# Kernel optimization log

Measured on AMD Instinct MI355X. Metric: run time of the kernel, lower is better.

## Reference

```python
"""One inference step of a hybrid streaming encoder (Hymba-style parallel head groups), DEPTH layers.

Trunk: input LayerNorm, then per layer
  combined input projection -> [multi-scale causal pooling group (512 ch) | mLSTM matrix-memory group (4 heads x 128)]
  -> concat -> output projection -> x = LN(alpha*x + mix)   (DeepNorm post-LN)
  -> SwiGLU FFN -> x = LN(alpha*x + ffn)

Inputs:
  x_prompt      (BATCH, SEQ, D_MODEL)          first SEQ frames of BATCH new streams, positions 0..SEQ-1
  x_sample      (DEC_BATCH, DEC_SEQ, D_MODEL)  next frames of DEC_BATCH running streams, positions PAST_LEN..
  state_pool    (DEPTH, DEC_BATCH, POOL_HIST, POOL_WIDTH)          last POOL_HIST pooling-input rows
  state_mlstm_C (DEPTH, DEC_BATCH, MLSTM_HEADS, HEAD_DIM, HEAD_DIM) stabilised matrix memory (key x value)
  state_mlstm_n (DEPTH, DEC_BATCH, MLSTM_HEADS, HEAD_DIM)           stabilised normaliser
  state_mlstm_m (DEPTH, DEC_BATCH, MLSTM_HEADS)                     running-max stabiliser
  followed by the weights.
Returns (y_prompt, y_sample, pool_prompt, C_prompt, n_prompt, m_prompt, pool_sample, C_sample, n_sample, m_sample):
  y_prompt (BATCH, SEQ, D_MODEL); y_sample (DEC_BATCH, DEC_SEQ, D_MODEL);
  pool_* (DEPTH, B, POOL_HIST, POOL_WIDTH); C_* (DEPTH, B, H, HEAD_DIM, HEAD_DIM); n_* (DEPTH, B, H, HEAD_DIM); m_* (DEPTH, B, H)
  with B = BATCH for the prompt group and B = DEC_BATCH for the sample group.
"""
import jax, jax.numpy as jnp
from jax import lax
import numpy as np

D_MODEL = 1024
BATCH = 8
SEQ = 8192
DEPTH = 1
DEC_BATCH = 32
DEC_SEQ = 32
PAST_LEN = 1024

CHUNK = 64
MIX_WIDTH = D_MODEL
POOL_WIDTH = MIX_WIDTH // 2
POOL_WINDOWS = (2, 4, 8, 16)
POOL_GROUPS = len(POOL_WINDOWS)
POOL_GROUP_WIDTH = POOL_WIDTH // POOL_GROUPS
POOL_HIST = max(POOL_WINDOWS) - 1
MLSTM_WIDTH = MIX_WIDTH - POOL_WIDTH
MLSTM_HEADS = 4
HEAD_DIM = MLSTM_WIDTH // MLSTM_HEADS
D_FF = -(-8 * D_MODEL // (3 * 256)) * 256
IN_COLS = POOL_WIDTH + 4 * MLSTM_WIDTH + 2 * MLSTM_HEADS
SPLITS = [int(s) for s in np.cumsum([POOL_WIDTH, MLSTM_WIDTH, MLSTM_WIDTH, MLSTM_WIDTH, MLSTM_WIDTH, MLSTM_HEADS])]
ALPHA = (2.0 * DEPTH) ** 0.25
BETA = (8.0 * DEPTH) ** -0.25
LN_EPS = 1e-5


def layer_norm(x, g, b):
    xf = x.astype(jnp.float32)
    mu = jnp.mean(xf, axis=-1, keepdims=True)
    var = jnp.mean(jnp.square(xf - mu), axis=-1, keepdims=True)
    y = (xf - mu) * lax.rsqrt(var + LN_EPS) * g.astype(jnp.float32) + b.astype(jnp.float32)
    return y.astype(x.dtype)


def pool_mixer(u, hist, pos0, w_pool, pool_scale):
    T = u.shape[1]
    ext = jnp.concatenate([hist.astype(u.dtype), u], axis=1)
    extf = ext.astype(jnp.float32)
    cs = jnp.pad(jnp.cumsum(extf, axis=1), ((0, 0), (1, 0), (0, 0)))
    end = cs[:, POOL_HIST + 1:POOL_HIST + 1 + T]
    idx = pos0 + jnp.arange(T) + 1
    outs = []
    for g, w in enumerate(POOL_WINDOWS):
        ch = slice(g * POOL_GROUP_WIDTH, (g + 1) * POOL_GROUP_WIDTH)
        start = cs[:, POOL_HIST + 1 - w:POOL_HIST + 1 - w + T, ch]
        cnt = jnp.minimum(idx, w).astype(jnp.float32)[None, :, None]
        outs.append((end[..., ch] - start) / cnt - extf[:, POOL_HIST:, ch])
    d = jnp.stack(outs, axis=2)
    p = jnp.einsum('btgc,gcd->btgd', d, w_pool.astype(jnp.float32)).reshape(u.shape)
    p = p * pool_scale.astype(jnp.float32)
    return p.astype(u.dtype), ext[:, -POOL_HIST:]


def mlstm_chunk(carry, inp):
    C, n, m = carry
    q, k, v, ig, logf = inp
    L = q.shape[2]
    b = jnp.cumsum(logf, axis=-1)
    m_t = b + jnp.maximum(m[..., None], lax.cummax(ig - b, axis=2))
    dec = jnp.exp(b + m[..., None] - m_t)
    causal = jnp.tril(jnp.ones((L, L), dtype=bool))
    log_d = b[..., :, None] - b[..., None, :] + ig[..., None, :] - m_t[..., :, None]
    dmat = jnp.exp(jnp.where(causal, log_d, -jnp.inf))
    s = jnp.einsum('bhtd,bhsd->bhts', q, k) * dmat
    num = dec[..., None] * jnp.einsum('bhtk,bhkv->bhtv', q, C) + jnp.einsum('bhts,bhsv->bhtv', s, v)
    den = dec * jnp.einsum('bhtk,bhk->bht', q, n) + jnp.sum(s, axis=-1)
    h = num / jnp.maximum(jnp.abs(den), jnp.exp(-m_t))[..., None]
    m_new = m_t[..., -1]
    w_state = jnp.exp(b[..., -1] + m - m_new)
    w_row = jnp.exp(b[..., -1:] - b + ig - m_new[..., None])
    C_new = w_state[..., None, None] * C + jnp.einsum('bhs,bhsk,bhsv->bhkv', w_row, k, v)
    n_new = w_state[..., None] * n + jnp.einsum('bhs,bhsk->bhk', w_row, k)
    return (C_new, n_new, m_new), h


def mlstm_mixer(q, k, v, o, ig, fg, C0, n0, m0, norm_g):
    B, T, _ = q.shape
    L = min(T, CHUNK)
    nc = T // L
    f32 = jnp.float32

    def heads(a):
        return a.reshape(B, nc, L, MLSTM_HEADS, HEAD_DIM).transpose(1, 0, 3, 2, 4).astype(f32)

    def gates(a):
        return a.reshape(B, nc, L, MLSTM_HEADS).transpose(1, 0, 3, 2).astype(f32)

    xs = (heads(q), heads(k) * (HEAD_DIM ** -0.5), heads(v), gates(ig), jax.nn.log_sigmoid(gates(fg)))
    carry, hs = lax.scan(mlstm_chunk, (C0.astype(f32), n0.astype(f32), m0.astype(f32)), xs)
    h = hs.transpose(1, 0, 3, 2, 4).reshape(B, T, MLSTM_HEADS, HEAD_DIM)
    mu = jnp.mean(h, axis=-1, keepdims=True)
    var = jnp.mean(jnp.square(h - mu), axis=-1, keepdims=True)
    h = ((h - mu) * lax.rsqrt(var + LN_EPS)).reshape(B, T, MLSTM_WIDTH)
    h = h * norm_g.astype(f32) * jax.nn.sigmoid(o.astype(f32))
    return h.astype(q.dtype), carry


def trunk_layer(x, pool_hist, C0, n0, m0, pos0, w_in, b_in, w_pool, pool_scale, mlstm_norm_g, w_out,
                ln1_g, ln1_b, w_gate, w_up, w_down, ln2_g, ln2_b):
    proj = x @ w_in + b_in
    u, q, k, v, o, ig, fg = jnp.split(proj, SPLITS, axis=-1)
    p_out, pool_new = pool_mixer(u, pool_hist, pos0, w_pool, pool_scale)
    m_out, (C, n, m) = mlstm_mixer(q, k, v, o, ig, fg, C0, n0, m0, mlstm_norm_g)
    mix = jnp.concatenate([p_out, m_out], axis=-1) @ w_out
    h = layer_norm(ALPHA * x + mix, ln1_g, ln1_b)
    ff = (jax.nn.silu(h @ w_gate) * (h @ w_up)) @ w_down
    y = layer_norm(ALPHA * h + ff, ln2_g, ln2_b)
    dt = x.dtype
    return y, (pool_new.astype(dt), C.astype(dt), n.astype(dt), m.astype(dt))


def setup_inputs(seed: int = 0) -> dict:
    key = jax.random.key(seed)
    ks = jax.random.split(key, 24)
    f32 = jnp.float32

    def nrm(k, shape, s):
        return jax.random.normal(k, shape, f32) * s

    x_prompt = nrm(ks[0], (BATCH, SEQ, D_MODEL), 1.0)
    x_sample = nrm(ks[1], (DEC_BATCH, DEC_SEQ, D_MODEL), 1.0)
    state_pool = nrm(ks[2], (DEPTH, DEC_BATCH, POOL_HIST, POOL_WIDTH), 1.0)
    state_mlstm_C = nrm(ks[3], (DEPTH, DEC_BATCH, MLSTM_HEADS, HEAD_DIM, HEAD_DIM), 0.3)
    state_mlstm_n = nrm(ks[4], (DEPTH, DEC_BATCH, MLSTM_HEADS, HEAD_DIM), 0.3)
    state_mlstm_m = nrm(ks[5], (DEPTH, DEC_BATCH, MLSTM_HEADS), 1.0)
    ln_in_g = 1.0 + nrm(ks[6], (D_MODEL,), 0.02)
    ln_in_b = nrm(ks[7], (D_MODEL,), 0.01)
    col_scale = jnp.ones((IN_COLS,), f32).at[SPLITS[2]:SPLITS[3]].set(BETA)
    w_in = nrm(ks[8], (DEPTH, D_MODEL, IN_COLS), D_MODEL ** -0.5) * col_scale
    f_bias = jnp.concatenate([jnp.zeros((IN_COLS - MLSTM_HEADS,), f32), jnp.linspace(3.0, 6.0, MLSTM_HEADS)])
    b_in = nrm(ks[9], (DEPTH, IN_COLS), 0.01) + f_bias
    w_pool = nrm(ks[10], (DEPTH, POOL_GROUPS, POOL_GROUP_WIDTH, POOL_GROUP_WIDTH), POOL_GROUP_WIDTH ** -0.5)
    pool_scale = 1.0 + nrm(ks[11], (DEPTH, POOL_WIDTH), 0.02)
    mlstm_norm_g = 1.0 + nrm(ks[12], (DEPTH, MLSTM_WIDTH), 0.02)
    w_out = nrm(ks[13], (DEPTH, MIX_WIDTH, D_MODEL), BETA * MIX_WIDTH ** -0.5)
    ln1_g = 1.0 + nrm(ks[14], (DEPTH, D_MODEL), 0.02)
    ln1_b = nrm(ks[15], (DEPTH, D_MODEL), 0.01)
    w_gate = nrm(ks[16], (DEPTH, D_MODEL, D_FF), D_MODEL ** -0.5)
    w_up = nrm(ks[17], (DEPTH, D_MODEL, D_FF), D_MODEL ** -0.5)
    w_down = nrm(ks[18], (DEPTH, D_FF, D_MODEL), BETA * D_FF ** -0.5)
    ln2_g = 1.0 + nrm(ks[19], (DEPTH, D_MODEL), 0.02)
    ln2_b = nrm(ks[20], (DEPTH, D_MODEL), 0.01)
    return {'x_prompt': x_prompt, 'x_sample': x_sample, 'state_pool': state_pool,
            'state_mlstm_C': state_mlstm_C, 'state_mlstm_n': state_mlstm_n, 'state_mlstm_m': state_mlstm_m,
            'ln_in_g': ln_in_g, 'ln_in_b': ln_in_b, 'w_in': w_in, 'b_in': b_in, 'w_pool': w_pool,
            'pool_scale': pool_scale, 'mlstm_norm_g': mlstm_norm_g, 'w_out': w_out,
            'ln1_g': ln1_g, 'ln1_b': ln1_b, 'w_gate': w_gate, 'w_up': w_up, 'w_down': w_down,
            'ln2_g': ln2_g, 'ln2_b': ln2_b}


def reference(x_prompt, x_sample, state_pool, state_mlstm_C, state_mlstm_n, state_mlstm_m,
              ln_in_g, ln_in_b, w_in, b_in, w_pool, pool_scale, mlstm_norm_g, w_out,
              ln1_g, ln1_b, w_gate, w_up, w_down, ln2_g, ln2_b):
    dt = x_prompt.dtype
    bp = x_prompt.shape[0]
    hp = layer_norm(x_prompt, ln_in_g, ln_in_b)
    hs = layer_norm(x_sample, ln_in_g, ln_in_b)
    zero_pool = jnp.zeros((bp, POOL_HIST, POOL_WIDTH), dt)
    zero_C = jnp.zeros((bp, MLSTM_HEADS, HEAD_DIM, HEAD_DIM), dt)
    zero_n = jnp.zeros((bp, MLSTM_HEADS, HEAD_DIM), dt)
    zero_m = jnp.zeros((bp, MLSTM_HEADS), dt)
    acc_p = [[], [], [], []]
    acc_s = [[], [], [], []]
    for l in range(DEPTH):
        params = (w_in[l], b_in[l], w_pool[l], pool_scale[l], mlstm_norm_g[l], w_out[l],
                  ln1_g[l], ln1_b[l], w_gate[l], w_up[l], w_down[l], ln2_g[l], ln2_b[l])
        hp, st_p = trunk_layer(hp, zero_pool, zero_C, zero_n, zero_m, 0, *params)
        hs, st_s = trunk_layer(hs, state_pool[l], state_mlstm_C[l], state_mlstm_n[l], state_mlstm_m[l],
                               PAST_LEN, *params)
        for a, s in zip(acc_p, st_p):
            a.append(s)
        for a, s in zip(acc_s, st_s):
            a.append(s)
    pool_p, C_p, n_p, m_p = [jnp.stack(a) for a in acc_p]
    pool_s, C_s, n_s, m_s = [jnp.stack(a) for a in acc_s]
    return (hp, hs, pool_p, C_p, n_p, m_p, pool_s, C_s, n_s, m_s)
```

## Files before the change

kernel.hip:

```cpp
#include <hip/hip_runtime.h>
#include <hip/hip_cooperative_groups.h>
#include <cstdio>
namespace cg = cooperative_groups;
namespace pg8 {
#define PG8_LAS __attribute__((address_space(3)))
typedef unsigned short bf16_t;
typedef short bf16x8 __attribute__((ext_vector_type(8)));
typedef float f32x4 __attribute__((ext_vector_type(4)));
typedef unsigned u32x4 __attribute__((ext_vector_type(4)));
constexpr int BM = 256, BK = 64, HALF = 128, HTB = HALF * BK * 2  , STAGE_BYTES = 8 * HTB, NXCD = 8, WGM = 8;

__host__ __device__ __forceinline__ int lds_byte(int r, int c) { const int st = (r >> 4) * 2 + (c >> 5), rr = r & 15, cc = c & 31, ob = rr * 64 + cc * 2; return st * 1024 + (ob ^ (((ob >> 9) & 1) << 5)); }
__host__ __device__ __forceinline__ void stage_rc(int b, int& R, int& C) { const int st = b / 1024, sb = b % 1024, swz = sb ^ (((sb >> 9) & 1) << 5); R = (st >> 1) * 16 + swz / 64; C = (st & 1) * 32 + (swz % 64) / 2; }
__host__ __device__ __forceinline__ int perm32(int rho) { const int n = rho >> 4, i = rho & 15; return 8 * (i >> 2) + 4 * n + (i & 3); }

struct Unit { int pm, pn, kt0, nkt; };
struct Gemm { const bf16_t* A; const bf16_t* Bt; int M, N, K; };
struct StaticOrder {
    int nM, nN, nwg, G, c;
    __host__ __device__ void init(int M, int N, int G_, int c_) { nM = M / BM; nN = N / BM; nwg = nM * nN; G = G_; c = c_; }
    __host__ __device__ bool next(int i, Unit& u) const {
        const long L = (long)i * G + c; if (L >= nwg) return false;
        int wgid = (int)L; { const int q = nwg / NXCD, r = nwg % NXCD, xcd = wgid % NXCD, off = wgid / NXCD; wgid = (xcd < r ? xcd * (q + 1) : r * (q + 1) + (xcd - r) * q) + off; }
        const int nig = WGM * nN, gid = wgid / nig, fm = gid * WGM, gsz = (nM - fm) < WGM ? (nM - fm) : WGM;
        u.pm = fm + ((wgid % nig) % gsz); u.pn = (wgid % nig) / gsz; u.kt0 = 0; u.nkt = 0; return true;
    }
    __device__ __forceinline__ void a_ready(const Unit&) const {}
    __device__ __forceinline__ void done(const Unit&) const {}
};
__device__ __forceinline__ unsigned cvt_pk_bf16(float lo, float hi) { unsigned r; asm volatile("v_cvt_pk_bf16_f32 %0, %1, %2" : "=v"(r) : "v"(lo), "v"(hi)); return r; }
template <class Epi, class Sched>
__device__ __forceinline__ void gemm_phase(PG8_LAS unsigned char* lds, const Gemm g, const Sched& S, const Epi& E) {
    int tid_ = threadIdx.x; asm volatile("" : "+v"(tid_)); const int tid = tid_, wid = __builtin_amdgcn_readfirstlane(tid >> 6), lane = tid & 63, wr = wid >> 2, wc = wid & 3, fr = lane & 15, fq = lane >> 4;
    const int K = g.K;
    unsigned voffA[2], voffB[2];
#pragma unroll
    for (int i = 0; i < 2; ++i) { int R, C; stage_rc(tid * 16 + i * 8192, R, C); const int Rb = Epi::PERM ? ((R & ~31) + perm32(R & 31)) : R;
        voffA[i] = (unsigned)(R * K + C) * 2u; voffB[i] = (unsigned)(Rb * K + C) * 2u; }
    const size_t kstep = (size_t)(BK * 2);
    const size_t hstep = (size_t)HALF * K * 2;
    const size_t tstep = 2 * hstep;
    const unsigned ldsw = (unsigned)wid * 1024u;
    const int aoff = lds_byte(wr * 64 + fr, fq * 8), boff = lds_byte(wc * 32 + fr, fq * 8);
#define PG8_SA(b, h) (((b) * 2 + (h)) * HTB)
#define PG8_SB(b, h) ((4 + (b) * 2 + (h)) * HTB)
#define PG8_STAGE(bufoff, gbase, voff) do { _Pragma("unroll") for (int _i = 0; _i < 2; ++_i) \
        __builtin_amdgcn_global_load_lds((const unsigned*)((const char*)(gbase) + (voff)[_i]), (PG8_LAS unsigned*)(lds + (bufoff) + ldsw + _i * 8192), 16, 0, 0); } while (0)
#define PG8_LDA(dst, b, h) do { _Pragma("unroll") for (int m = 0; m < 4; ++m) _Pragma("unroll") for (int k = 0; k < 2; ++k) dst[m][k] = *(const PG8_LAS bf16x8*)(lds + PG8_SA(b, h) + aoff + m * 2048 + k * 1024); } while (0)
#define PG8_LDB(dst, b, h) do { _Pragma("unroll") for (int n = 0; n < 2; ++n) _Pragma("unroll") for (int k = 0; k < 2; ++k) dst[n][k] = *(const PG8_LAS bf16x8*)(lds + PG8_SB(b, h) + boff + n * 2048 + k * 1024); } while (0)
#define PG8_MMA(ai, bj, At, Bt) do { __builtin_amdgcn_s_setprio(1); _Pragma("unroll") for (int m = 0; m < 4; ++m) _Pragma("unroll") for (int n = 0; n < 2; ++n) _Pragma("unroll") for (int k = 0; k < 2; ++k) \
        acc[ai][bj][m][n] = __builtin_amdgcn_mfma_f32_16x16x32_bf16(Bt[n][k], At[m][k], acc[ai][bj][m][n], 0, 0, 0); __builtin_amdgcn_s_setprio(0); } while (0)
#define PG8_WAIT_V(n) asm volatile("s_waitcnt vmcnt(" #n ")" ::: "memory")
#define PG8_WAIT_L(n) asm volatile("s_waitcnt lgkmcnt(" #n ")" ::: "memory")
#define PG8_BAR __builtin_amdgcn_s_barrier()
#define PG8_SCHED __builtin_amdgcn_sched_barrier(0)
    Unit cur, nxt; int ui = 0;
    if (!S.next(0, cur)) return;
    f32x4 acc[2][2][4][2];
#pragma unroll
    for (int a = 0; a < 2; ++a)
#pragma unroll
        for (int b = 0; b < 2; ++b)
#pragma unroll
            for (int m = 0; m < 4; ++m)
#pragma unroll
                for (int n = 0; n < 2; ++n) acc[a][b][m][n] = (f32x4){0.f, 0.f, 0.f, 0.f};
    bf16x8 At[4][2], B0[2][2], B1[2][2];
    const char* cA = (const char*)g.A + (size_t)cur.pm * tstep + (size_t)cur.kt0 * kstep; const char* cB = (const char*)g.Bt + (size_t)cur.pn * tstep + (size_t)cur.kt0 * kstep;
    S.a_ready(cur);
    PG8_STAGE(PG8_SB(0, 0), cB, voffB); PG8_STAGE(PG8_SA(0, 0), cA, voffA); PG8_STAGE(PG8_SB(0, 1), cB + hstep, voffB); PG8_STAGE(PG8_SA(0, 1), cA + hstep, voffA);
    if (wr == 1) PG8_BAR;
    PG8_WAIT_V(4); PG8_BAR;
    PG8_STAGE(PG8_SB(1, 0), cB + kstep, voffB); PG8_STAGE(PG8_SA(1, 0), cA + kstep, voffA); PG8_STAGE(PG8_SB(1, 1), cB + hstep + kstep, voffB);
    PG8_WAIT_V(6); PG8_BAR;
    for (;;) {
        const bool has_next = S.next(ui + 1, nxt);
        const char* nA = has_next ? (const char*)g.A + (size_t)nxt.pm * tstep + (size_t)nxt.kt0 * kstep : cA; const char* nB = has_next ? (const char*)g.Bt + (size_t)nxt.pn * tstep + (size_t)nxt.kt0 * kstep : cB;
        const int nt = cur.nkt;
        for (int t = 0; t < nt; t += 2) {
            const bool last = (t == nt - 2);
            const char* a1 = cA + (size_t)(t + 1) * kstep;
            const char* a2 = last ? nA : cA + (size_t)(t + 2) * kstep; const char* b2 = last ? nB : cB + (size_t)(t + 2) * kstep;
            const char* a3 = a2 + kstep; const char* b3 = b2 + kstep;
            if (last && has_next) S.a_ready(nxt);
            PG8_LDB(B0, 0, 0); PG8_SCHED; PG8_LDA(At, 0, 0); PG8_STAGE(PG8_SA(1, 1), a1 + hstep, voffA);
            PG8_WAIT_L(8); PG8_BAR; PG8_WAIT_L(0); PG8_MMA(0, 0, At, B0); PG8_BAR; PG8_SCHED;
            PG8_LDB(B1, 0, 1); PG8_STAGE(PG8_SB(0, 0), b2, voffB);
            PG8_BAR; PG8_WAIT_L(0); PG8_MMA(0, 1, At, B1); PG8_BAR;
            PG8_LDA(At, 0, 1); PG8_STAGE(PG8_SA(0, 0), a2, voffA);
            PG8_BAR; PG8_WAIT_L(0); PG8_MMA(1, 0, At, B0); PG8_BAR; PG8_SCHED;
            PG8_STAGE(PG8_SB(0, 1), b2 + hstep, voffB);
            PG8_WAIT_V(6); PG8_BAR; PG8_MMA(1, 1, At, B1); PG8_BAR;
            PG8_LDB(B0, 1, 0); PG8_SCHED; PG8_LDA(At, 1, 0); PG8_STAGE(PG8_SA(0, 1), a2 + hstep, voffA);
            PG8_WAIT_L(8); PG8_BAR; PG8_WAIT_L(0); PG8_MMA(0, 0, At, B0); PG8_BAR; PG8_SCHED;
            PG8_LDB(B1, 1, 1); PG8_STAGE(PG8_SB(1, 0), b3, voffB);
            PG8_BAR; PG8_WAIT_L(0); PG8_MMA(0, 1, At, B1); PG8_BAR;
            PG8_LDA(At, 1, 1); PG8_STAGE(PG8_SA(1, 0), a3, voffA);
            PG8_BAR; PG8_WAIT_L(0); PG8_MMA(1, 0, At, B0); PG8_BAR; PG8_SCHED;
            PG8_STAGE(PG8_SB(1, 1), b3 + hstep, voffB);
            PG8_WAIT_V(6); PG8_BAR; PG8_MMA(1, 1, At, B1); PG8_BAR;
        }
        if constexpr (!Epi::AFTER_DRAIN) { E(acc, cur, wr, wc, fr, fq); S.done(cur); }
        if (!has_next) break;
#pragma unroll
        for (int a = 0; a < 2; ++a)
#pragma unroll
            for (int b = 0; b < 2; ++b)
#pragma unroll
                for (int m = 0; m < 4; ++m)
#pragma unroll
                    for (int n = 0; n < 2; ++n) acc[a][b][m][n] = (f32x4){0.f, 0.f, 0.f, 0.f};
        cur = nxt; cA = nA; cB = nB; ++ui;
    }
    PG8_WAIT_V(0);
    if (wr == 0) PG8_BAR;
    PG8_BAR;
    if constexpr (Epi::AFTER_DRAIN) { E.fused(acc, cur, wr, wc, fr, fq, lds, wid, lane); S.done(cur); }
#undef PG8_SA
#undef PG8_SB
#undef PG8_STAGE
#undef PG8_LDA
#undef PG8_LDB
#undef PG8_MMA
#undef PG8_WAIT_V
#undef PG8_WAIT_L
#undef PG8_BAR
#undef PG8_SCHED
}
}

using pg8::bf16_t; using pg8::bf16x8; using pg8::f32x4; using pg8::u32x4;
#define LAS __attribute__((address_space(3)))
typedef unsigned u32x2 __attribute__((ext_vector_type(2)));

constexpr int DM = 1024, NB = 8, SEQ = 8192, DB = 32, DS = 32;
constexpr int MP = NB * SEQ, MS = DB * DS, MT = MP + MS;
constexpr int NPROJ = 2560, INCOLS = 2568, DFF = 2816;
constexpr int SCN = 16;
constexpr float ALPHA = 1.189207115002721f, KSCALE = 0.08838834764831845f, LN_EPS = 1e-5f;

constexpr size_t al256(size_t x) { return (x + 255) & ~(size_t)255; }
constexpr size_t WS_BAR = 0;
constexpr size_t WS_WIN = 16384;
constexpr size_t WS_WOUT = WS_WIN + al256((size_t)NPROJ * DM * 2);
constexpr size_t WS_WGU = WS_WOUT + al256((size_t)DM * DM * 2);
constexpr size_t WS_WDN = WS_WGU + al256((size_t)2 * DFF * DM * 2);
constexpr size_t WS_WPOOL = WS_WDN + al256((size_t)DM * DFF * 2);
constexpr size_t WS_BIAS = WS_WPOOL + al256((size_t)4 * 128 * 128 * 2);
constexpr size_t WS_GATES = WS_BIAS + al256((size_t)NPROJ * 4);
constexpr size_t WS_MTAB = WS_GATES + al256((size_t)MT * 8 * 4);
constexpr size_t WS_BTAB = WS_MTAB + al256((size_t)32 * 132 * 4);
constexpr size_t WS_GTAB = WS_BTAB + al256((size_t)32 * 128 * 4);
constexpr size_t WS_DST = WS_GTAB + al256((size_t)MT * 4 * 16);
constexpr size_t WS_DN = WS_DST + al256((size_t)224 * 16384 * 4);
constexpr size_t WS_H0 = WS_DN + al256((size_t)224 * 128 * 4);
constexpr size_t WS_PROJ = WS_H0 + al256((size_t)MT * DM * 2);
constexpr size_t WS_MIX = WS_PROJ + al256((size_t)MT * NPROJ * 2);
constexpr size_t WS_END = WS_MIX + al256((size_t)MT * DM * 2);
constexpr size_t WS_SLAB = WS_END;
constexpr size_t WS_END2 = WS_SLAB + (size_t)11 * 1024 * 1024 * 4;
constexpr size_t WS_R2 = WS_END2;
constexpr size_t WS_END3 = WS_R2 + al256((size_t)MT * DM * 2);
constexpr size_t WS_R1 = WS_PROJ;
constexpr size_t WS_ACT = WS_PROJ;
static_assert((size_t)MT * DFF * 2 <= WS_END - WS_PROJ, "act does not fit");

constexpr size_t O_Y = 0;
constexpr size_t O_POOLP = (size_t)MT * DM;
constexpr size_t O_CP = O_POOLP + (size_t)NB * 15 * 512;
constexpr size_t O_NP = O_CP + (size_t)NB * 4 * 16384;
constexpr size_t O_MP = O_NP + (size_t)NB * 4 * 128;
constexpr size_t O_POOLS = O_MP + (size_t)NB * 4;
constexpr size_t O_CS = O_POOLS + (size_t)DB * 15 * 512;
constexpr size_t O_NS = O_CS + (size_t)DB * 4 * 16384;
constexpr size_t O_MS = O_NS + (size_t)DB * 4 * 128;
constexpr size_t O_END = O_MS + (size_t)DB * 4;

struct Params { const float* in[21]; float* out; unsigned char* ws; };

__device__ __forceinline__ int fresh_tid() { int t = threadIdx.x; asm volatile("" : "+v"(t)); return t; }
__device__ __forceinline__ float bf2f(unsigned x) { return __uint_as_float(x << 16); }
__device__ __forceinline__ float bflo(unsigned w) { return __uint_as_float(w << 16); }
__device__ __forceinline__ float bfhi(unsigned w) { return __uint_as_float(w & 0xffff0000u); }
__device__ __forceinline__ unsigned pk2(float lo, float hi) { return pg8::cvt_pk_bf16(lo, hi); }
__device__ __forceinline__ float wave_sum(float v) {
#pragma unroll
    for (int o = 32; o; o >>= 1) v += __shfl_xor(v, o);
    return v; }
__device__ __forceinline__ float wave_max(float v) {
#pragma unroll
    for (int o = 32; o; o >>= 1) v = fmaxf(v, __shfl_xor(v, o));
    return v; }
__device__ __forceinline__ float scan_sum(float x, int lane) {
#pragma unroll
    for (int o = 1; o < 64; o <<= 1) { const float y = __shfl_up(x, o); if (lane >= o) x += y; }
    return x; }
__device__ __forceinline__ float scan_max(float x, int lane) {
#pragma unroll
    for (int o = 1; o < 64; o <<= 1) { const float y = __shfl_up(x, o); if (lane >= o) x = fmaxf(x, y); }
    return x; }
__device__ __forceinline__ float logsigmoid(float x) { return fminf(x, 0.f) - log1pf(expf(-fabsf(x))); }
__device__ __forceinline__ bf16x8 ldfrag(LAS const unsigned char* base, int row, int strideB, int kbyte) { return *(LAS const bf16x8*)(base + row * strideB + kbyte); }
#define LDS_BARRIER() do { asm volatile("s_waitcnt lgkmcnt(0)" ::: "memory"); __builtin_amdgcn_s_barrier(); asm volatile("" ::: "memory"); } while (0)
#define MFMA16(a, b, c) __builtin_amdgcn_mfma_f32_16x16x32_bf16((a), (b), (c), 0, 0, 0)

#define XB_TMO      128
#define XB_XCNT(j)  (256  + 64 * (j))
#define XB_XSUB(j)  (1280 + 64 * (j))
#define XB_XGEN(j)  (2304 + 64 * (j))
#define XB_TOP      3328
#define XB_TOPGEN   3392
#define XCD_BAR_WORDS 3456
#define XB_SPIN_CAP (1u << 18)
__device__ __forceinline__ unsigned xb_ld(unsigned* p)              { return __hip_atomic_load(p, __ATOMIC_RELAXED, __HIP_MEMORY_SCOPE_AGENT); }
__device__ __forceinline__ unsigned xb_add(unsigned* p, unsigned v) { return __hip_atomic_fetch_add(p, v, __ATOMIC_RELAXED, __HIP_MEMORY_SCOPE_AGENT); }
__device__ __forceinline__ unsigned xb_xcc_id() { return (unsigned)__builtin_amdgcn_s_getreg((3 << 11) | 20) & 0xFu; }
#define XB_SPIN(cond, bar) do { unsigned _sp = 0; while (cond) { __builtin_amdgcn_s_sleep(1); \
    if ((++_sp & 255u) == 0u) { if (xb_ld(&(bar)[XB_TMO])) break; if (_sp > XB_SPIN_CAP) { atomicAdd(&(bar)[XB_TMO], 1u); break; } } } } while (0)

struct XcdBarrier {
    unsigned* bar; unsigned x;
    volatile LAS unsigned* st;
};

__device__ __forceinline__ XcdBarrier xcd_barrier_post(unsigned* bar, volatile LAS unsigned* st) {
    XcdBarrier b; b.bar = bar; b.x = xb_xcc_id(); b.st = st;
    if (threadIdx.x == 0) (void)xb_add(&bar[XB_XCNT(b.x)], 1u);
    return b;
}
__device__ __forceinline__ void xcd_barrier_complete(unsigned* bar, unsigned x, unsigned& nloc, unsigned& nx) {
    const unsigned G = gridDim.x * gridDim.y * gridDim.z;
    unsigned sum, cnt, mine, sp = 0u;
    for (;;) {
        sum = 0u; cnt = 0u; mine = 0u;
#pragma unroll
        for (unsigned j = 0; j < 16; ++j) { const unsigned c = xb_ld(&bar[XB_XCNT(j)]); sum += c; cnt += (c > 0u) ? 1u : 0u; mine = (j == x) ? c : mine; }
        if (sum == G) break;
        __builtin_amdgcn_s_sleep(1);
        if ((++sp & 255u) == 0u) { if (xb_ld(&bar[XB_TMO])) break; if (sp > XB_SPIN_CAP) { atomicAdd(&bar[XB_TMO], 1u); break; } }
    }
    nloc = mine > 0u ? mine : 1u; nx = cnt > 0u ? cnt : 1u;
}

__device__ __forceinline__ void xcd_barrier(const XcdBarrier& b) {
    asm volatile("s_waitcnt vmcnt(0)" ::: "memory");
    __syncthreads();
    if (threadIdx.x == 0) {
        unsigned* bar = b.bar;
        __builtin_amdgcn_s_waitcnt(0);
        unsigned nloc = b.st[0], nx = b.st[1];
        if (nloc == 0u) { xcd_barrier_complete(bar, b.x, nloc, nx); b.st[0] = nloc; b.st[1] = nx; }
        const unsigned old = xb_add(&bar[XB_XSUB(b.x)], 1u);
        const unsigned gen = old / nloc;
        if (old + 1u == (gen + 1u) * nloc) {
            __builtin_amdgcn_fence(__ATOMIC_RELEASE, "agent");
            asm volatile("s_waitcnt vmcnt(0)" ::: "memory");
            const unsigned og = xb_add(&bar[XB_TOP], 1u);
            const unsigned tg = og / nx;
            if (og + 1u == (tg + 1u) * nx) xb_add(&bar[XB_TOPGEN], 1u);
            else XB_SPIN(xb_ld(&bar[XB_TOPGEN]) == tg, bar);
            __builtin_amdgcn_fence(__ATOMIC_ACQUIRE, "agent");
            xb_add(&bar[XB_XGEN(b.x)], 1u);
            asm volatile("s_waitcnt vmcnt(0)" ::: "memory");
        } else {
            XB_SPIN(xb_ld(&bar[XB_XGEN(b.x)]) == gen, bar);
            __builtin_amdgcn_fence(__ATOMIC_ACQUIRE, "agent");
            asm volatile("s_waitcnt vmcnt(0)" ::: "memory");
        }
    }
    __syncthreads();
}

struct SplitOrder {
    int nN, nP, S, nkt, G, c;
    __device__ __forceinline__ void init(int N, int Ktiles, int S_, int G_, int c_) { nN = N / 256; nP = 256 * nN; S = S_; nkt = Ktiles; G = G_; c = c_; }
    __device__ __forceinline__ bool next(int i, pg8::Unit& u) const {
        const long L = (long)i * G + c;
        if (L >= nP + 4 * nN * S) return false;
        int pm, pn, k0 = 0, kn = nkt;
        if (L < nP) { int wgid = (int)L; { const int q = nP / 8, xcd = wgid % 8, off = wgid / 8; wgid = xcd * q + off; }
            const int nig = 8 * nN, gid = wgid / nig, fm = gid * 8; pm = fm + ((wgid % nig) % 8); pn = (wgid % nig) / 8; }
        else { const int j = (int)(L - nP), su = j / S, sl = j - su * S; pm = 256 + su / nN; pn = su % nN; kn = nkt / S; k0 = sl * kn; }
        u.pm = pm; u.pn = pn; u.kt0 = k0; u.nkt = kn; return true;
    }
    __device__ __forceinline__ void a_ready(const pg8::Unit&) const {}
    __device__ __forceinline__ void done(const pg8::Unit&) const {}
};

struct EpiBf16B {
    static constexpr bool PERM = true, AFTER_DRAIN = false;
    bf16_t* O; int ldc; const float* bias;
    __device__ __forceinline__ void operator()(const f32x4 (&acc)[2][2][4][2], const pg8::Unit& u, int wr, int wc, int fr, int fq) const {
        const int row0 = u.pm * 256 + wr * 64 + fr, col0 = u.pn * 256 + wc * 32 + 8 * fq;
        f32x4 bv[2][2];
#pragma unroll
        for (int bj = 0; bj < 2; ++bj)
#pragma unroll
            for (int n = 0; n < 2; ++n) bv[bj][n] = *(const f32x4*)(bias + col0 + bj * 128 + 4 * n);
#pragma unroll
        for (int ai = 0; ai < 2; ++ai)
#pragma unroll
            for (int m = 0; m < 4; ++m) { bf16_t* rowp = O + (size_t)(row0 + ai * 128 + m * 16) * ldc + col0;
#pragma unroll
                for (int bj = 0; bj < 2; ++bj) { const f32x4 v0 = acc[ai][bj][m][0] + bv[bj][0], v1 = acc[ai][bj][m][1] + bv[bj][1];
                    u32x4 w; w.x = pk2(v0[0], v0[1]); w.y = pk2(v0[2], v0[3]); w.z = pk2(v1[0], v1[1]); w.w = pk2(v1[2], v1[3]);
                    *(u32x4*)(rowp + bj * 128) = w; } }
    }
};
struct EpiRes {
    static constexpr bool PERM = true, AFTER_DRAIN = false;
    const bf16_t* base; bf16_t* out; float* slab; int nkt_full;
    __device__ __forceinline__ void operator()(const f32x4 (&acc)[2][2][4][2], const pg8::Unit& u, int wr, int wc, int fr, int fq) const {
        const int row0 = u.pm * 256 + wr * 64 + fr, col0 = u.pn * 256 + wc * 32 + 8 * fq;
        if (u.nkt != nkt_full) {
            float* sp = slab + (size_t)(u.kt0 / u.nkt) * (1024 * 1024) + (size_t)(row0 - MP) * DM + col0;
#pragma unroll
            for (int ai = 0; ai < 2; ++ai)
#pragma unroll
                for (int m = 0; m < 4; ++m)
#pragma unroll
                    for (int bj = 0; bj < 2; ++bj)
#pragma unroll
                        for (int n = 0; n < 2; ++n) *(f32x4*)(sp + (size_t)(ai * 128 + m * 16) * DM + bj * 128 + 4 * n) = acc[ai][bj][m][n];
            return; }
#pragma unroll
        for (int ai = 0; ai < 2; ++ai)
#pragma unroll
            for (int m = 0; m < 4; ++m) { const size_t off = (size_t)(row0 + ai * 128 + m * 16) * DM + col0;
#pragma unroll
                for (int bj = 0; bj < 2; ++bj) { const u32x4 b = *(const u32x4*)(base + off + bj * 128); const f32x4 a0 = acc[ai][bj][m][0], a1 = acc[ai][bj][m][1];
                    u32x4 w; w.x = pk2(ALPHA * bflo(b.x) + a0[0], ALPHA * bfhi(b.x) + a0[1]); w.y = pk2(ALPHA * bflo(b.y) + a0[2], ALPHA * bfhi(b.y) + a0[3]);
                    w.z = pk2(ALPHA * bflo(b.z) + a1[0], ALPHA * bfhi(b.z) + a1[1]); w.w = pk2(ALPHA * bflo(b.w) + a1[2], ALPHA * bfhi(b.w) + a1[3]);
                    *(u32x4*)(out + off + bj * 128) = w; } }
    }
};
__device__ __forceinline__ float fsigmoid(float x) { return __builtin_amdgcn_rcpf(1.0f + __expf(-x)); }
__device__ __forceinline__ float swiglu(float g, float u) { return g * u * fsigmoid(g); }
struct EpiSwiglu {
    static constexpr bool PERM = true, AFTER_DRAIN = false;
    bf16_t* O;
    __device__ __forceinline__ void operator()(const f32x4 (&acc)[2][2][4][2], const pg8::Unit& u, int wr, int wc, int fr, int fq) const {
        const int row0 = u.pm * 256 + wr * 64 + fr, col0 = u.pn * 128 + wc * 32 + 8 * fq;
#pragma unroll
        for (int ai = 0; ai < 2; ++ai)
#pragma unroll
            for (int m = 0; m < 4; ++m) { bf16_t* rowp = O + (size_t)(row0 + ai * 128 + m * 16) * DFF + col0;
                const f32x4 g0 = acc[ai][0][m][0], g1 = acc[ai][0][m][1], u0 = acc[ai][1][m][0], u1 = acc[ai][1][m][1];
                u32x4 w; w.x = pk2(swiglu(g0[0], u0[0]), swiglu(g0[1], u0[1])); w.y = pk2(swiglu(g0[2], u0[2]), swiglu(g0[3], u0[3]));
                w.z = pk2(swiglu(g1[0], u1[0]), swiglu(g1[1], u1[1])); w.w = pk2(swiglu(g1[2], u1[2]), swiglu(g1[3], u1[3]));
                *(u32x4*)rowp = w; }
    }
};

constexpr int TR_TILES = 640 + 256 + 704 + 704 + 704 + 16;
struct TileDesc { const float* src; bf16_t* dst; int ld, K, mode, k0, n0; };
__device__ __forceinline__ TileDesc tile_desc(const Params& p, int t) {
    TileDesc d; unsigned char* ws = p.ws;
    if (t < 640) { d.src = p.in[8]; d.ld = INCOLS; d.K = DM; d.mode = 3; d.dst = (bf16_t*)(ws + WS_WIN); }
    else if (t < 896) { t -= 640; d.src = p.in[13]; d.ld = DM; d.K = DM; d.mode = 0; d.dst = (bf16_t*)(ws + WS_WOUT); }
    else if (t < 1600) { t -= 896; d.src = p.in[16]; d.ld = DFF; d.K = DM; d.mode = 1; d.dst = (bf16_t*)(ws + WS_WGU); }
    else if (t < 2304) { t -= 1600; d.src = p.in[17]; d.ld = DFF; d.K = DM; d.mode = 2; d.dst = (bf16_t*)(ws + WS_WGU); }
    else if (t < 3008) { t -= 2304; d.src = p.in[18]; d.ld = DM; d.K = DFF; d.mode = 0; d.dst = (bf16_t*)(ws + WS_WDN); }
    else { t -= 3008; const int g = t >> 2; t &= 3; d.src = p.in[10] + g * 16384; d.ld = 128; d.K = 128; d.mode = 0; d.dst = (bf16_t*)(ws + WS_WPOOL) + g * 16384; }
    const int nkt = d.K >> 6; d.k0 = (t % nkt) * 64; d.n0 = (t / nkt) * 64; return d;
}

__device__ __forceinline__ void phase0(const Params& p, LAS unsigned char* lds) {
    const int tid = fresh_tid(), lane = tid & 63, wave = tid >> 6, G = gridDim.x, bx = blockIdx.x;
    unsigned char* ws = p.ws;
    LAS float* T = (LAS float*)lds;
    {
        const int r = tid >> 3, cs = (tid & 7) * 8;
        int t = bx; float4 a = make_float4(0.f, 0.f, 0.f, 0.f), b = a; TileDesc d = tile_desc(p, t < TR_TILES ? t : 0);
        if (t < TR_TILES) { const float* s = d.src + (size_t)(d.k0 + r) * d.ld + d.n0 + cs; a = *(const float4*)s; b = *(const float4*)(s + 4); }
#pragma unroll 1
        for (; t < TR_TILES; t += G) {
            { LAS float* q = T + r * 65 + cs; q[0] = a.x; q[1] = a.y; q[2] = a.z; q[3] = a.w; q[4] = b.x; q[5] = b.y; q[6] = b.z; q[7] = b.w; }
            const TileDesc dn = tile_desc(p, t + G < TR_TILES ? t + G : 0);
            if (t + G < TR_TILES) { const float* s = dn.src + (size_t)(dn.k0 + r) * dn.ld + dn.n0 + cs; a = *(const float4*)s; b = *(const float4*)(s + 4); }
            LDS_BARRIER();
            { const int n = tid >> 3, ks = (tid & 7) * 8, gn = d.n0 + n; float v[8];
#pragma unroll
              for (int i = 0; i < 8; ++i) v[i] = T[(ks + i) * 65 + n];
              const float sc = (d.mode == 3 && gn >= 1024 && gn < 1536) ? KSCALE : 1.0f;
              const int drow = (d.mode == 1) ? 256 * (gn >> 7) + (gn & 127) : (d.mode == 2) ? 256 * (gn >> 7) + 128 + (gn & 127) : gn;
              u32x4 w; w.x = pk2(v[0] * sc, v[1] * sc); w.y = pk2(v[2] * sc, v[3] * sc); w.z = pk2(v[4] * sc, v[5] * sc); w.w = pk2(v[6] * sc, v[7] * sc);
              *(u32x4*)(d.dst + (size_t)drow * d.K + d.k0 + ks) = w; }
            LDS_BARRIER();
            d = dn;
        }
    }
    { float* bs = (float*)(ws + WS_BIAS); const float* b_in = p.in[9];
      for (int i = bx * 512 + tid; i < NPROJ; i += G * 512) bs[i] = b_in[i] * ((i >= 1024 && i < 1536) ? KSCALE : 1.0f); }
    f32x4 wlo[4][4], whi[4][4];
    { const float* w_in = p.in[8];
#pragma unroll
      for (int i = 0; i < 4; ++i)
#pragma unroll
          for (int e = 0; e < 4; ++e) { const float* wp = w_in + (size_t)(i * 256 + lane * 4 + e) * INCOLS + NPROJ; wlo[i][e] = *(const f32x4*)wp; whi[i][e] = *(const f32x4*)(wp + 4); } }
    const float* lg = p.in[6]; const float* lb = p.in[7]; const float* b_in = p.in[9];
    bf16_t* h0 = (bf16_t*)(ws + WS_H0); float* gates = (float*)(ws + WS_GATES);
    const float gb_perm = lane < 8 ? b_in[NPROJ + (((lane & 1) << 2) | (lane & 2) | ((lane >> 2) & 1))] : 0.f;
    int row = bx * 8 + wave; float4 v[4];
    if (row < MT) { const float* x = row < MP ? p.in[0] + (size_t)row * DM : p.in[1] + (size_t)(row - MP) * DM;
#pragma unroll
        for (int i = 0; i < 4; ++i) v[i] = *(const float4*)(x + i * 256 + lane * 4); }
#pragma unroll 1
    for (; row < MT; row += G * 8) {
        const int nrow = row + G * 8; float4 nv[4];
        if (nrow < MT) { const float* x = nrow < MP ? p.in[0] + (size_t)nrow * DM : p.in[1] + (size_t)(nrow - MP) * DM;
#pragma unroll
            for (int i = 0; i < 4; ++i) nv[i] = *(const float4*)(x + i * 256 + lane * 4); }
        else {
#pragma unroll
            for (int i = 0; i < 4; ++i) nv[i] = make_float4(0.f, 0.f, 0.f, 0.f); }
        float s = 0.f;
#pragma unroll
        for (int i = 0; i < 4; ++i) s += (v[i].x + v[i].y) + (v[i].z + v[i].w);
        const float mu = wave_sum(s) * (1.0f / DM);
        float q = 0.f;
#pragma unroll
        for (int i = 0; i < 4; ++i) { v[i].x -= mu; v[i].y -= mu; v[i].z -= mu; v[i].w -= mu; q += (v[i].x * v[i].x + v[i].y * v[i].y) + (v[i].z * v[i].z + v[i].w * v[i].w); }
        const float rstd = rsqrtf(wave_sum(q) * (1.0f / DM) + LN_EPS);
        f32x4 glo = (f32x4){0.f, 0.f, 0.f, 0.f}, ghi = glo;
#pragma unroll
        for (int i = 0; i < 4; ++i) { const int c = i * 256 + lane * 4; const float4 gg = *(const float4*)(lg + c), bb = *(const float4*)(lb + c);
            float4 y; y.x = v[i].x * rstd * gg.x + bb.x; y.y = v[i].y * rstd * gg.y + bb.y; y.z = v[i].z * rstd * gg.z + bb.z; y.w = v[i].w * rstd * gg.w + bb.w;
            u32x2 w; w.x = pk2(y.x, y.y); w.y = pk2(y.z, y.w); *(u32x2*)(h0 + (size_t)row * DM + c) = w;
            glo += y.x * wlo[i][0] + y.y * wlo[i][1] + y.z * wlo[i][2] + y.w * wlo[i][3];
            ghi += y.x * whi[i][0] + y.y * whi[i][1] + y.z * whi[i][2] + y.w * whi[i][3]; }
        { const bool b0 = lane & 1, b1 = lane & 2, b2 = lane & 4;
          f32x4 k4, s4;
#pragma unroll
          for (int j = 0; j < 4; ++j) { k4[j] = b0 ? ghi[j] : glo[j]; s4[j] = b0 ? glo[j] : ghi[j]; }
#pragma unroll
          for (int j = 0; j < 4; ++j) k4[j] += __shfl_xor(s4[j], 1);
          float k2a = b1 ? k4[2] : k4[0], k2b = b1 ? k4[3] : k4[1];
          k2a += __shfl_xor(b1 ? k4[0] : k4[2], 2); k2b += __shfl_xor(b1 ? k4[1] : k4[3], 2);
          float k1 = b2 ? k2b : k2a; k1 += __shfl_xor(b2 ? k2a : k2b, 4);
          k1 += __shfl_xor(k1, 8); k1 += __shfl_xor(k1, 16); k1 += __shfl_xor(k1, 32);
          const int gidx = ((lane & 1) << 2) | (lane & 2) | ((lane >> 2) & 1);
          if (lane < 8) gates[(size_t)row * 8 + gidx] = k1 + gb_perm; }
#pragma unroll
        for (int i = 0; i < 4; ++i) v[i] = nv[i];
    }
}

__device__ __forceinline__ void gate_scan(const Params& p, LAS unsigned char* lds) {
    const int tid = fresh_tid(), lane = tid & 63, wave = tid >> 6;
    const float* gates = (const float*)(p.ws + WS_GATES); float* mtab = (float*)(p.ws + WS_MTAB); float* btab = (float*)(p.ws + WS_BTAB);
    f32x4* gtab = (f32x4*)(p.ws + WS_GTAB);
    LAS float* sA = (LAS float*)lds; LAS float* sB = sA + 128; LAS float* sM = sA + 256;
    for (int chain = blockIdx.x; chain < 32; chain += gridDim.x) {
        const int batch = chain >> 2, head = chain & 3;
        for (int c = wave; c < 128; c += 8) {
            const size_t row = (size_t)batch * SEQ + c * 64 + lane;
            const float ig = gates[row * 8 + head], fg = gates[row * 8 + 4 + head];
            const float b = scan_sum(logsigmoid(fg), lane); const float A = wave_max(ig - b); const float bl = __shfl(b, 63);
            if (lane == 0) { sA[c] = A; sB[c] = bl; }
        }
        __syncthreads();
        if (tid == 0) { float m = 0.f; mtab[chain * 132] = 0.f; sM[0] = 0.f;
            for (int c = 0; c < 128; ++c) { m = sB[c] + fmaxf(m, sA[c]); mtab[chain * 132 + c + 1] = m; sM[c + 1] = m; btab[chain * 128 + c] = sB[c]; }
            p.out[O_MP + chain] = m; }
        __syncthreads();
        for (int c = wave; c < 128; c += 8) {
            const size_t row = (size_t)batch * SEQ + c * 64 + lane;
            const float ig = gates[row * 8 + head], fg = gates[row * 8 + 4 + head];
            const float b = scan_sum(logsigmoid(fg), lane); const float a = ig - b; const float m_prev = sM[c];
            const float M = fmaxf(m_prev, scan_max(a, lane));
            gtab[row * 4 + head] = (f32x4){a, M, expf(m_prev - M), expf(-(b + M))};
        }
        __syncthreads();
    }
    for (int s = blockIdx.x * 8 + wave; s < DB * 4; s += gridDim.x * 8) {
        const int b_ = s >> 2, head = s & 3; const bool valid = lane < 32; const size_t row = (size_t)MP + b_ * 32 + (lane & 31);
        const float ig = gates[row * 8 + head], fg = gates[row * 8 + 4 + head]; const float m_prev = p.in[5][s];
        const float b = scan_sum(valid ? logsigmoid(fg) : 0.f, lane); const float a = valid ? ig - b : -1e30f;
        const float M = fmaxf(m_prev, scan_max(a, lane));
        if (valid) gtab[row * 4 + head] = (f32x4){a, M, expf(m_prev - M), expf(-(b + M))};
        if (lane == 31) p.out[O_MS + s] = b + M;
    }
}

constexpr int L_Q = 0, L_K = 17408, L_KW = 34816, L_V = 52224, L_CT = 69632, L_S = 104448, L_G = 113664;
typedef short s16x4 __attribute__((ext_vector_type(4)));
__device__ __forceinline__ bf16x8 ldfrag_tr(LAS const unsigned char* base, int row0, int col0, int lane) {
    const int g = lane >> 4, q = (lane & 15) >> 2, pp = lane & 3;
    LAS const unsigned char* a = base + (row0 + 8 * g + q) * 272 + (col0 + 4 * pp) * 2;
    const s16x4 lo = __builtin_amdgcn_ds_read_tr16_b64_v4i16((LAS s16x4*)a);
    const s16x4 hi = __builtin_amdgcn_ds_read_tr16_b64_v4i16((LAS s16x4*)(a + 4 * 272));
    return __builtin_shufflevector(lo, hi, 0, 1, 2, 3, 4, 5, 6, 7);
}

template <bool FULL>
__device__ __forceinline__ void mlstm_run(const Params& p, LAS unsigned char* lds, f32x4 (&accC)[2][4], f32x4 (&accN)[2], int row0, int head, int nch, int L) {
    const int tid = fresh_tid(), lane = tid & 63, wave = __builtin_amdgcn_readfirstlane(tid >> 6), l15 = lane & 15, l4 = lane >> 4, st = wave & 3, tp = wave >> 2;
    const bf16_t* proj = (const bf16_t*)(p.ws + WS_PROJ); const f32x4* gtab = (const f32x4*)(p.ws + WS_GTAB);
    bf16_t* mix = (bf16_t*)(p.ws + WS_MIX);
    LAS unsigned short* sQ = (LAS unsigned short*)(lds + L_Q); LAS unsigned short* sK = (LAS unsigned short*)(lds + L_K);
    LAS unsigned short* sKW = (LAS unsigned short*)(lds + L_KW); LAS unsigned short* sV = (LAS unsigned short*)(lds + L_V);
    LAS unsigned short* sS = (LAS unsigned short*)(lds + L_S); LAS float* sH = (LAS float*)(lds + L_Q);
    LAS float* gA = (LAS float*)(lds + L_G); LAS float* gM = gA + 64; LAS float* gDec = gA + 128; LAS float* gEinv = gA + 192; LAS float* gW = gA + 256;
    LAS float* gQn = gA + 320; LAS float* gDi = gA + 384; LAS float* gN = gA + 448; LAS float* scal = gA + 576; LAS float* gNg = gA + 584;
    const bf16x8 ones = (bf16x8){0x3F80, 0x3F80, 0x3F80, 0x3F80, 0x3F80, 0x3F80, 0x3F80, 0x3F80};
    const int tok0 = tid >> 4, dsg = tid & 15;
    const int orow = tid >> 3, oseg = tid & 7;
    u32x4 kq[2], kk[2], kv[2]; f32x4 pgt = (f32x4){0.f, 0.f, 0.f, 0.f};
    if (FULL && tid < 128) gNg[tid] = p.in[12][head * 128 + tid];
#pragma unroll
    for (int i = 0; i < 2; ++i) { const int tok = tok0 + 32 * i; const bool valid = tok < L; const u32x4 z = (u32x4){0u, 0u, 0u, 0u};
        const bf16_t* src = proj + (size_t)(row0 + tok) * NPROJ + head * 128 + dsg * 8;
        kk[i] = valid ? *(const u32x4*)(src + 1024) : z; kv[i] = valid ? *(const u32x4*)(src + 1536) : z;
        if (FULL) kq[i] = valid ? *(const u32x4*)(src + 512) : z; else kq[i] = z; }
    if (wave == 0 && lane < L) pgt = gtab[(size_t)(row0 + lane) * 4 + head];
#pragma unroll 1
    for (int c = 0; c < nch; ++c) {
        const int r0 = row0 + c * 64;
        if (wave == 0) {
            const bool valid = lane < L; const float a = valid ? pgt[0] : -1e30f; const float Ml = __shfl(pgt[1], L - 1);
            gA[lane] = a; gM[lane] = valid ? pgt[1] : Ml; gDec[lane] = valid ? pgt[2] : 0.f; gEinv[lane] = valid ? pgt[3] : 1.f; gW[lane] = valid ? __expf(a - Ml) : 0.f;
            if (lane == L - 1) scal[0] = pgt[2];
        }
        if (FULL) {
#pragma unroll
            for (int i = 0; i < 2; ++i)
#pragma unroll
                for (int n = 0; n < 4; ++n) { u32x2 w; w.x = pk2(accC[i][n][0], accC[i][n][1]); w.y = pk2(accC[i][n][2], accC[i][n][3]);
                    *(LAS u32x2*)(lds + L_CT + (64 * tp + 16 * n + l15) * 272 + (32 * st + 16 * i + 4 * l4) * 2) = w; }
            if (tp == 0 && l15 == 0) {
#pragma unroll
                for (int i = 0; i < 2; ++i) *(LAS f32x4*)(gN + 32 * st + 16 * i + 4 * l4) = accN[i]; }
        }
#pragma unroll
        for (int i = 0; i < 2; ++i) { const int tok = tok0 + 32 * i;
            if (FULL) { *(LAS u32x4*)(sQ + tok * 136 + dsg * 8) = kq[i]; *(LAS u32x4*)(sK + tok * 136 + dsg * 8) = kk[i]; }
            *(LAS u32x4*)(sV + tok * 136 + dsg * 8) = kv[i]; }
        LDS_BARRIER();
#pragma unroll
        for (int i = 0; i < 2; ++i) { const int tok = tok0 + 32 * i; const float w = gW[tok]; u32x4 o;
            o.x = pk2(bflo(kk[i].x) * w, bfhi(kk[i].x) * w); o.y = pk2(bflo(kk[i].y) * w, bfhi(kk[i].y) * w);
            o.z = pk2(bflo(kk[i].z) * w, bfhi(kk[i].z) * w); o.w = pk2(bflo(kk[i].w) * w, bfhi(kk[i].w) * w);
            *(LAS u32x4*)(sKW + tok * 136 + dsg * 8) = o; }
        if (c + 1 < nch) {
#pragma unroll
            for (int i = 0; i < 2; ++i) { const int tok = tok0 + 32 * i;
                const bf16_t* src = proj + (size_t)(r0 + 64 + tok) * NPROJ + head * 128 + dsg * 8;
                kk[i] = *(const u32x4*)(src + 1024); kv[i] = *(const u32x4*)(src + 1536);
                if (FULL) kq[i] = *(const u32x4*)(src + 512); }
            if (wave == 0) pgt = gtab[(size_t)(r0 + 64 + lane) * 4 + head];
        }
        f32x4 nacc[4];
#pragma unroll
        for (int n = 0; n < 4; ++n) nacc[n] = (f32x4){0.f, 0.f, 0.f, 0.f};
        if (FULL) {
            f32x4 sacc[2]; sacc[0] = (f32x4){0.f, 0.f, 0.f, 0.f}; sacc[1] = sacc[0];
#pragma unroll
            for (int ks = 0; ks < 4; ++ks) { const int kb = (32 * ks + 8 * l4) * 2;
                const bf16x8 a = ldfrag(lds + L_K, 16 * st + l15, 272, kb);
#pragma unroll
                for (int tt = 0; tt < 2; ++tt) { const bf16x8 b = ldfrag(lds + L_Q, 16 * (2 * tp + tt) + l15, 272, kb); sacc[tt] = MFMA16(a, b, sacc[tt]); } }
#pragma unroll
            for (int tt = 0; tt < 2; ++tt) { const int t = 16 * (2 * tp + tt) + l15; const float Mt = gM[t]; float dv[4];
#pragma unroll
                for (int j = 0; j < 4; ++j) { const int s = 16 * st + 4 * l4 + j; dv[j] = (s <= t) ? sacc[tt][j] * __expf(gA[s] - Mt) : 0.f; }
                u32x2 w; w.x = pk2(dv[0], dv[1]); w.y = pk2(dv[2], dv[3]); *(LAS u32x2*)(lds + L_S + t * 144 + (16 * st + 4 * l4) * 2) = w; }
#pragma unroll
            for (int ks = 0; ks < 4; ++ks) { const int kb = (32 * ks + 8 * l4) * 2;
                const bf16x8 a = ldfrag(lds + L_Q, 16 * st + l15, 272, kb);
#pragma unroll
                for (int n = 0; n < 4; ++n) { const bf16x8 b = ldfrag(lds + L_CT, 64 * tp + 16 * n + l15, 272, kb); nacc[n] = MFMA16(a, b, nacc[n]); } }
#pragma unroll
            for (int j = 0; j < 4; ++j) { const float dj = gDec[16 * st + 4 * l4 + j];
#pragma unroll
                for (int n = 0; n < 4; ++n) nacc[n][j] *= dj; }
            { float s = 0.f;
              const u32x4 q0 = *(LAS const u32x4*)(sQ + orow * 136 + oseg * 16), q1 = *(LAS const u32x4*)(sQ + orow * 136 + oseg * 16 + 8);
              const unsigned qw[8] = {q0.x, q0.y, q0.z, q0.w, q1.x, q1.y, q1.z, q1.w};
#pragma unroll
              for (int e = 0; e < 8; ++e) s += bflo(qw[e]) * gN[oseg * 16 + 2 * e] + bfhi(qw[e]) * gN[oseg * 16 + 2 * e + 1];
              s += __shfl_xor(s, 1); s += __shfl_xor(s, 2); s += __shfl_xor(s, 4);
              if (oseg == 0) gQn[orow] = s; }
        }
        LDS_BARRIER();
        if (FULL) {
            const u32x4 s0 = *(LAS const u32x4*)(sS + orow * 72 + oseg * 8);
            float s = (bflo(s0.x) + bfhi(s0.x)) + (bflo(s0.y) + bfhi(s0.y)) + (bflo(s0.z) + bfhi(s0.z)) + (bflo(s0.w) + bfhi(s0.w));
            s += __shfl_xor(s, 1); s += __shfl_xor(s, 2); s += __shfl_xor(s, 4);
            if (oseg == 0) { const float den = gDec[orow] * gQn[orow] + s; gDi[orow] = __builtin_amdgcn_rcpf(fmaxf(fabsf(den), gEinv[orow])); } }
        const float wsv = scal[0];
#pragma unroll
        for (int i = 0; i < 2; ++i) { accN[i] *= wsv;
#pragma unroll
            for (int n = 0; n < 4; ++n) accC[i][n] *= wsv; }
#pragma unroll
        for (int ks = 0; ks < 2; ++ks) { bf16x8 bv[4];
#pragma unroll
            for (int n = 0; n < 4; ++n) bv[n] = ldfrag_tr(lds + L_V, 32 * ks, 64 * tp + 16 * n, lane);
            if (FULL) { const bf16x8 a = ldfrag(lds + L_S, 16 * st + l15, 144, (32 * ks + 8 * l4) * 2);
#pragma unroll
                for (int n = 0; n < 4; ++n) nacc[n] = MFMA16(a, bv[n], nacc[n]); }
#pragma unroll
            for (int i = 0; i < 2; ++i) { const bf16x8 a = ldfrag_tr(lds + L_KW, 32 * ks, 32 * st + 16 * i, lane);
                accN[i] = MFMA16(a, ones, accN[i]);
#pragma unroll
                for (int n = 0; n < 4; ++n) accC[i][n] = MFMA16(a, bv[n], accC[i][n]); } }
        LDS_BARRIER();
        if (FULL) {
            u32x4 ow0 = (u32x4){0u, 0u, 0u, 0u}, ow1 = ow0;
            if (orow < L) { const bf16_t* op = proj + (size_t)(r0 + orow) * NPROJ + 2048 + head * 128 + oseg * 16; ow0 = *(const u32x4*)op; ow1 = *(const u32x4*)(op + 8); }
#pragma unroll
            for (int j = 0; j < 4; ++j) { const int t = 16 * st + 4 * l4 + j; const float di = gDi[t];
#pragma unroll
                for (int n = 0; n < 4; ++n) sH[t * 132 + 64 * tp + 16 * n + l15] = nacc[n][j] * di; }
            LDS_BARRIER();
            if (orow < L) {
                f32x4 x[4]; float s = 0.f;
#pragma unroll
                for (int e = 0; e < 4; ++e) { x[e] = *(LAS const f32x4*)(sH + orow * 132 + oseg * 16 + 4 * e); s += (x[e][0] + x[e][1]) + (x[e][2] + x[e][3]); }
                s += __shfl_xor(s, 1); s += __shfl_xor(s, 2); s += __shfl_xor(s, 4);
                const float mean = s * (1.0f / 128.0f); float q = 0.f;
#pragma unroll
                for (int e = 0; e < 4; ++e) { x[e] -= mean; q += (x[e][0] * x[e][0] + x[e][1] * x[e][1]) + (x[e][2] * x[e][2] + x[e][3] * x[e][3]); }
                q += __shfl_xor(q, 1); q += __shfl_xor(q, 2); q += __shfl_xor(q, 4);
                const float rstd = rsqrtf(q * (1.0f / 128.0f) + LN_EPS);
                const unsigned owv[8] = {ow0.x, ow0.y, ow0.z, ow0.w, ow1.x, ow1.y, ow1.z, ow1.w}; unsigned ov[8];
#pragma unroll
                for (int e = 0; e < 4; ++e) { const f32x4 g = *(LAS const f32x4*)(gNg + oseg * 16 + 4 * e);
                    const float y0 = x[e][0] * rstd * g[0] * fsigmoid(bflo(owv[2 * e])), y1 = x[e][1] * rstd * g[1] * fsigmoid(bfhi(owv[2 * e]));
                    const float y2 = x[e][2] * rstd * g[2] * fsigmoid(bflo(owv[2 * e + 1])), y3 = x[e][3] * rstd * g[3] * fsigmoid(bfhi(owv[2 * e + 1]));
                    ov[2 * e] = pk2(y0, y1); ov[2 * e + 1] = pk2(y2, y3); }
                bf16_t* mp = mix + (size_t)(r0 + orow) * DM + 512 + head * 128 + oseg * 16;
                *(u32x4*)mp = (u32x4){ov[0], ov[1], ov[2], ov[3]}; *(u32x4*)(mp + 8) = (u32x4){ov[4], ov[5], ov[6], ov[7]};
            }
            LDS_BARRIER();
        }
    }
}

constexpr int L_PW = 34816, L_PU = 69632;
template <int W>
__device__ __forceinline__ void pool_diff(LAS unsigned char* lds, bool sample, int tilepos0) {
    const int tid = fresh_tid(), co = tid & 15, t0 = (tid >> 4) * 4;
#pragma unroll 1
    for (int tt = 0; tt < 4; ++tt) {
        const int t = t0 + tt; const int sgi = sample ? (t >> 5) : 0, lt = sample ? (t & 31) : t;
        const int rowbase = sample ? sgi * 47 + 15 + lt : 15 + t;
        const int cnt = sample ? W : min(tilepos0 + t + 1, W);
        float sum[8];
#pragma unroll
        for (int e = 0; e < 8; ++e) sum[e] = 0.f;
        u32x4 x0 = (u32x4){0u, 0u, 0u, 0u};
#pragma unroll
        for (int j = 0; j < W; ++j) { const u32x4 r = *(LAS const u32x4*)(lds + L_PU + (rowbase - j) * 272 + co * 16); if (j == 0) x0 = r;
            sum[0] += bflo(r.x); sum[1] += bfhi(r.x); sum[2] += bflo(r.y); sum[3] += bfhi(r.y); sum[4] += bflo(r.z); sum[5] += bfhi(r.z); sum[6] += bflo(r.w); sum[7] += bfhi(r.w); }
        const float inv = 1.0f / (float)cnt;
        u32x4 w; w.x = pk2(sum[0] * inv - bflo(x0.x), sum[1] * inv - bfhi(x0.x)); w.y = pk2(sum[2] * inv - bflo(x0.y), sum[3] * inv - bfhi(x0.y));
        w.z = pk2(sum[4] * inv - bflo(x0.z), sum[5] * inv - bfhi(x0.z)); w.w = pk2(sum[6] * inv - bflo(x0.w), sum[7] * inv - bfhi(x0.w));
        *(LAS u32x4*)(lds + t * 272 + co * 16) = w; }
}

__device__ __forceinline__ void pool_fetch(const Params& p, int item, int tid, u32x4 (&pf)[6]) {
    const int g = item & 3, R0 = (item >> 2) * 128;
    const bf16_t* proj = (const bf16_t*)(p.ws + WS_PROJ); const float* hist = p.in[2];
    if (R0 < MP) {
        const int seqrow0 = (R0 / SEQ) * SEQ, tilepos0 = R0 - seqrow0;
        u32x4 raw[6];
#pragma unroll
        for (int i = 0; i < 6; ++i) { const int piece = tid + 512 * i, e = piece >> 4, seg = piece & 15; int pos = tilepos0 - 15 + (e < 143 ? e : 142); pos = pos < 0 ? 0 : pos;
            raw[i] = *(const u32x4*)(proj + (size_t)(seqrow0 + pos) * NPROJ + g * 128 + seg * 8); }
#pragma unroll
        for (int i = 0; i < 6; ++i) { const int piece = tid + 512 * i, e = piece >> 4; const bool valid = (e < 143) && (tilepos0 - 15 + e >= 0);
            pf[i] = valid ? raw[i] : (u32x4){0u, 0u, 0u, 0u}; }
    } else {
#pragma unroll
        for (int i = 0; i < 6; ++i) { const int piece = tid + 512 * i, e = piece >> 4, seg = piece & 15; u32x4 val = (u32x4){0u, 0u, 0u, 0u};
            if (e < 188) { const int sgi = e / 47, le = e - sgi * 47, b = ((R0 - MP) >> 5) + sgi;
                if (le < 15) { const float* hp = hist + ((size_t)b * 15 + le) * 512 + g * 128 + seg * 8; const float4 a = *(const float4*)hp, c4 = *(const float4*)(hp + 4);
                    val.x = pk2(a.x, a.y); val.y = pk2(a.z, a.w); val.z = pk2(c4.x, c4.y); val.w = pk2(c4.z, c4.w); }
                else val = *(const u32x4*)(proj + (size_t)(MP + b * 32 + le - 15) * NPROJ + g * 128 + seg * 8); }
            pf[i] = val; }
    }
}

__device__ __forceinline__ void pool_loop(const Params& p, LAS unsigned char* lds, int first, int stride, int end) {
    const int tid = fresh_tid(), lane = tid & 63, wave = __builtin_amdgcn_readfirstlane(tid >> 6), l15 = lane & 15, l4 = lane >> 4, st = wave & 3, tp = wave >> 2;
    bf16_t* mix = (bf16_t*)(p.ws + WS_MIX); const float* pscale = p.in[11];
    if (first >= end) return;
    u32x4 pf[6]; pool_fetch(p, first, tid, pf);
    int gw = -1;
#pragma unroll 1
    for (int item = first; item < end; item += stride) {
        const int g = item & 3, R0 = (item >> 2) * 128;
        const bool sample = R0 >= MP; const int tilepos0 = sample ? 0 : R0 - (R0 / SEQ) * SEQ;
        if (g != gw) { const bf16_t* Wp = (const bf16_t*)(p.ws + WS_WPOOL) + g * 16384; gw = g;
#pragma unroll
            for (int i = 0; i < 4; ++i) { const int piece = tid + 512 * i, row = piece >> 4, seg = piece & 15;
                *(LAS u32x4*)(lds + L_PW + row * 272 + seg * 16) = *(const u32x4*)(Wp + row * 128 + seg * 8); } }
#pragma unroll
        for (int i = 0; i < 6; ++i) { const int piece = tid + 512 * i, e = piece >> 4, seg = piece & 15; if (e < 188) *(LAS u32x4*)(lds + L_PU + e * 272 + seg * 16) = pf[i]; }
        LDS_BARRIER();
        if (item + stride < end) pool_fetch(p, item + stride, tid, pf);
        if (g == 0) pool_diff<2>(lds, sample, tilepos0); else if (g == 1) pool_diff<4>(lds, sample, tilepos0); else if (g == 2) pool_diff<8>(lds, sample, tilepos0); else pool_diff<16>(lds, sample, tilepos0);
        LDS_BARRIER();
        f32x4 acc[2][4];
#pragma unroll
        for (int i = 0; i < 2; ++i)
#pragma unroll
            for (int n = 0; n < 4; ++n) acc[i][n] = (f32x4){0.f, 0.f, 0.f, 0.f};
#pragma unroll
        for (int ks = 0; ks < 4; ++ks) { const int kb = (32 * ks + 8 * l4) * 2; bf16x8 bv[4];
#pragma unroll
            for (int n = 0; n < 4; ++n) bv[n] = ldfrag(lds, 64 * tp + 16 * n + l15, 272, kb);
#pragma unroll
            for (int i = 0; i < 2; ++i) { const bf16x8 a = ldfrag(lds + L_PW, 32 * st + 16 * i + l15, 272, kb);
#pragma unroll
                for (int n = 0; n < 4; ++n) acc[i][n] = MFMA16(a, bv[n], acc[i][n]); } }
        LDS_BARRIER();
#pragma unroll
        for (int i = 0; i < 2; ++i) { const int d0 = 32 * st + 16 * i + 4 * l4; const float4 ps = *(const float4*)(pscale + g * 128 + d0);
#pragma unroll
            for (int n = 0; n < 4; ++n) { const int t = 64 * tp + 16 * n + l15;
                u32x2 w; w.x = pk2(acc[i][n][0] * ps.x, acc[i][n][1] * ps.y); w.y = pk2(acc[i][n][2] * ps.z, acc[i][n][3] * ps.w);
                *(LAS u32x2*)(lds + t * 272 + d0 * 2) = w; } }
        LDS_BARRIER();
        { const int t = tid >> 2, sg = tid & 3; const u32x4 o0 = *(LAS const u32x4*)(lds + t * 272 + sg * 64), o1 = *(LAS const u32x4*)(lds + t * 272 + sg * 64 + 16),
            o2 = *(LAS const u32x4*)(lds + t * 272 + sg * 64 + 32), o3 = *(LAS const u32x4*)(lds + t * 272 + sg * 64 + 48);
          bf16_t* mp = mix + (size_t)(R0 + t) * DM + g * 128 + sg * 32; *(u32x4*)mp = o0; *(u32x4*)(mp + 8) = o1; *(u32x4*)(mp + 16) = o2; *(u32x4*)(mp + 24) = o3; }
    }
    LDS_BARRIER();
}

constexpr int N_S2 = 224, N_SMP = 128, N_POOL = (MT / 128) * 4;

__device__ __forceinline__ void phase2(const Params& p, LAS unsigned char* lds, int kinds) {
    const int tid = fresh_tid(), lane = tid & 63, wave = tid >> 6, l15 = lane & 15, l4 = lane >> 4, st = wave & 3, tp = wave >> 2;
    float* Dst = (float*)(p.ws + WS_DST); float* Dn = (float*)(p.ws + WS_DN); const float* mtab = (const float*)(p.ws + WS_MTAB);
    for (int it = blockIdx.x; it < N_S2 + N_SMP; it += gridDim.x) {
        if (it < N_S2) {
            if (!(kinds & 1)) continue;
            const int chain = it / 7, sc = it % 7, batch = chain >> 2, head = chain & 3;
            f32x4 accC[2][4], accN[2];
#pragma unroll
            for (int i = 0; i < 2; ++i) { accN[i] = (f32x4){0.f, 0.f, 0.f, 0.f};
#pragma unroll
                for (int n = 0; n < 4; ++n) accC[i][n] = (f32x4){0.f, 0.f, 0.f, 0.f}; }
            mlstm_run<false>(p, lds, accC, accN, batch * SEQ + sc * SCN * 64, head, SCN, 64);
#pragma unroll
            for (int i = 0; i < 2; ++i)
#pragma unroll
                for (int n = 0; n < 4; ++n)
#pragma unroll
                    for (int j = 0; j < 4; ++j) Dst[((size_t)it * 32 + (i * 4 + n) * 4 + j) * 512 + tid] = accC[i][n][j];
            if (tp == 0 && l15 == 0) {
#pragma unroll
                for (int i = 0; i < 2; ++i) *(f32x4*)(Dn + it * 128 + 32 * st + 16 * i + 4 * l4) = accN[i]; }
        } else {
            if (!(kinds & 2)) continue;
            const int s = it - N_S2, b = s >> 2, head = s & 3;
            const float* C0 = p.in[3] + (size_t)s * 16384; f32x4 accC[2][4], accN[2];
#pragma unroll
            for (int i = 0; i < 2; ++i) accN[i] = *(const f32x4*)(p.in[4] + s * 128 + 32 * st + 16 * i + 4 * l4);
#pragma unroll
            for (int i = 0; i < 2; ++i)
#pragma unroll
                for (int n = 0; n < 4; ++n)
#pragma unroll
                    for (int j = 0; j < 4; ++j) accC[i][n][j] = C0[(32 * st + 16 * i + 4 * l4 + j) * 128 + 64 * tp + 16 * n + l15];
            mlstm_run<true>(p, lds, accC, accN, MP + b * 32, head, 1, 32);
            float* Co = p.out + O_CS + (size_t)s * 16384;
#pragma unroll
            for (int i = 0; i < 2; ++i)
#pragma unroll
                for (int n = 0; n < 4; ++n)
#pragma unroll
                    for (int j = 0; j < 4; ++j) Co[(32 * st + 16 * i + 4 * l4 + j) * 128 + 64 * tp + 16 * n + l15] = accC[i][n][j];
            if (tp == 0 && l15 == 0) {
#pragma unroll
                for (int i = 0; i < 2; ++i) *(f32x4*)(p.out + O_NS + s * 128 + 32 * st + 16 * i + 4 * l4) = accN[i]; }
        }
    }
    if (kinds & 4) { const int G = gridDim.x; int first = blockIdx.x; while (first < N_S2 + N_SMP) first += G;
        pool_loop(p, lds, first - N_S2 - N_SMP, G, N_POOL); }
    const bf16_t* proj = (const bf16_t*)(p.ws + WS_PROJ);
    for (int idx = blockIdx.x * 512 + tid; idx < (NB + DB) * 15 * 512; idx += gridDim.x * 512) {
        if (idx < NB * 7680) { const int b = idx / 7680, rem = idx % 7680, i = rem >> 9, c = rem & 511;
            p.out[O_POOLP + idx] = bf2f(proj[(size_t)(b * SEQ + SEQ - 15 + i) * NPROJ + c]); }
        else { const int id2 = idx - NB * 7680, b = id2 / 7680, rem = id2 % 7680, i = rem >> 9, c = rem & 511;
            p.out[O_POOLS + id2] = bf2f(proj[(size_t)(MP + b * 32 + 17 + i) * NPROJ + c]); }
    }
}

__device__ __forceinline__ void phase3(const Params& p, LAS unsigned char* lds) {
    const int tid = fresh_tid(), lane = tid & 63, wave = tid >> 6, l15 = lane & 15, l4 = lane >> 4, st = wave & 3, tp = wave >> 2;
    const float* Dst = (const float*)(p.ws + WS_DST); const float* Dn = (const float*)(p.ws + WS_DN);
    const float* mtab = (const float*)(p.ws + WS_MTAB); const float* btab = (const float*)(p.ws + WS_BTAB);
    for (int it = blockIdx.x; it < 256; it += gridDim.x) {
        const int chain = it >> 3, sc = it & 7, batch = chain >> 2, head = chain & 3;
        f32x4 accC[2][4], accN[2];
#pragma unroll
        for (int i = 0; i < 2; ++i) { accN[i] = (f32x4){0.f, 0.f, 0.f, 0.f};
#pragma unroll
            for (int n = 0; n < 4; ++n) accC[i][n] = (f32x4){0.f, 0.f, 0.f, 0.f}; }
#pragma unroll 1
        for (int j = 0; j < sc; ++j) {
            float Bs = 0.f;
            for (int c = 0; c < SCN; ++c) Bs += btab[chain * 128 + j * SCN + c];
            const float Wj = expf(Bs + mtab[chain * 132 + j * SCN] - mtab[chain * 132 + (j + 1) * SCN]);
            const int item = chain * 7 + j;
#pragma unroll
            for (int i = 0; i < 2; ++i)
#pragma unroll
                for (int n = 0; n < 4; ++n)
#pragma unroll
                    for (int q = 0; q < 4; ++q) accC[i][n][q] = Wj * accC[i][n][q] + Dst[((size_t)item * 32 + (i * 4 + n) * 4 + q) * 512 + tid];
#pragma unroll
            for (int i = 0; i < 2; ++i) accN[i] = Wj * accN[i] + *(const f32x4*)(Dn + item * 128 + 32 * st + 16 * i + 4 * l4);
        }
        mlstm_run<true>(p, lds, accC, accN, batch * SEQ + sc * SCN * 64, head, SCN, 64);
        if (sc == 7) {
            float* Co = p.out + O_CP + (size_t)chain * 16384;
#pragma unroll
            for (int i = 0; i < 2; ++i)
#pragma unroll
                for (int n = 0; n < 4; ++n)
#pragma unroll
                    for (int j = 0; j < 4; ++j) Co[(32 * st + 16 * i + 4 * l4 + j) * 128 + 64 * tp + 16 * n + l15] = accC[i][n][j];
            if (tp == 0 && l15 == 0) {
#pragma unroll
                for (int i = 0; i < 2; ++i) *(f32x4*)(p.out + O_NP + chain * 128 + 32 * st + 16 * i + 4 * l4) = accN[i]; }
        }
    }
}

__device__ __forceinline__ void ln_load(const bf16_t* src, const float* slab, int S, const bf16_t* hb, int row, int lane, float4 (&v)[4]) {
    if (row >= MP) {
#pragma unroll
        for (int i = 0; i < 4; ++i) { const int c = i * 256 + lane * 4; const u32x2 h2 = *(const u32x2*)(hb + (size_t)row * DM + c);
            float4 a = make_float4(ALPHA * bflo(h2.x), ALPHA * bfhi(h2.x), ALPHA * bflo(h2.y), ALPHA * bfhi(h2.y));
            const float* sp = slab + (size_t)(row - MP) * DM + c;
#pragma unroll 1
            for (int sl = 0; sl < S; ++sl) { const float4 t = *(const float4*)(sp + (size_t)sl * (1024 * 1024)); a.x += t.x; a.y += t.y; a.z += t.z; a.w += t.w; }
            v[i] = a; }
    } else {
#pragma unroll
        for (int i = 0; i < 4; ++i) { const u32x2 r = *(const u32x2*)(src + (size_t)row * DM + i * 256 + lane * 4); v[i] = make_float4(bflo(r.x), bfhi(r.x), bflo(r.y), bfhi(r.y)); } }
}
template <bool TO_BF16>
__device__ __forceinline__ void ln_rows(const bf16_t* src, const float* gam, const float* bet, bf16_t* ob, float* of, const float* slab, int S, const bf16_t* hb) {
    const int tid = fresh_tid(), lane = tid & 63, wave = tid >> 6, stride = gridDim.x * 8;
    int row = blockIdx.x * 8 + wave; float4 v[4];
    if (row < MT) ln_load(src, slab, S, hb, row, lane, v);
#pragma unroll 1
    for (; row < MT; row += stride) {
        const int nrow = row + stride; float4 nv[4];
        if (nrow < MT) ln_load(src, slab, S, hb, nrow, lane, nv);
        else {
#pragma unroll
            for (int i = 0; i < 4; ++i) nv[i] = make_float4(0.f, 0.f, 0.f, 0.f); }
        float s = 0.f;
#pragma unroll
        for (int i = 0; i < 4; ++i) s += (v[i].x + v[i].y) + (v[i].z + v[i].w);
        const float mu = wave_sum(s) * (1.0f / DM); float q = 0.f;
#pragma unroll
        for (int i = 0; i < 4; ++i) { v[i].x -= mu; v[i].y -= mu; v[i].z -= mu; v[i].w -= mu; q += (v[i].x * v[i].x + v[i].y * v[i].y) + (v[i].z * v[i].z + v[i].w * v[i].w); }
        const float rstd = rsqrtf(wave_sum(q) * (1.0f / DM) + LN_EPS);
#pragma unroll
        for (int i = 0; i < 4; ++i) { const int c = i * 256 + lane * 4; const float4 gg = *(const float4*)(gam + c), bb = *(const float4*)(bet + c);
            float4 y; y.x = v[i].x * rstd * gg.x + bb.x; y.y = v[i].y * rstd * gg.y + bb.y; y.z = v[i].z * rstd * gg.z + bb.z; y.w = v[i].w * rstd * gg.w + bb.w;
            if (TO_BF16) { u32x2 w; w.x = pk2(y.x, y.y); w.y = pk2(y.z, y.w); *(u32x2*)(ob + (size_t)row * DM + c) = w; }
            else *(float4*)(of + (size_t)row * DM + c) = y; }
#pragma unroll
        for (int i = 0; i < 4; ++i) v[i] = nv[i];
    }
}

__global__ void __launch_bounds__(512) fwd_mega(Params p) {
    extern __shared__ __attribute__((aligned(16))) unsigned char smem[];
    LAS unsigned char* lds = (LAS unsigned char*)smem;
    cg::grid_group grid = cg::this_grid();
    volatile LAS unsigned* stw = (volatile LAS unsigned*)(lds + 131072);
    if (threadIdx.x == 0) { stw[0] = 0u; stw[1] = 0u; }
    __syncthreads();
    const XcdBarrier xbar = xcd_barrier_post((unsigned*)(p.ws + WS_BAR), stw);
    unsigned char* ws = p.ws;
    bf16_t* h0 = (bf16_t*)(ws + WS_H0); bf16_t* proj = (bf16_t*)(ws + WS_PROJ); bf16_t* mix = (bf16_t*)(ws + WS_MIX); bf16_t* act = (bf16_t*)(ws + WS_ACT);
    float* slab = (float*)(ws + WS_SLAB);
    const int G = gridDim.x, bx = blockIdx.x;
#ifndef DBL
#define DBL 0
#endif
    if (DBL & 0x800) { for (int i = 0; i < 10; ++i) xcd_barrier(xbar); }
    if (DBL & 1) { phase0(p, lds); xcd_barrier(xbar); }
    phase0(p, lds);
    grid.sync();
    gate_scan(p, lds);
    { pg8::Gemm g{h0, (const bf16_t*)(ws + WS_WIN), MT, NPROJ, DM}; SplitOrder S; S.init(NPROJ, DM / 64, 1, G, bx);
      EpiBf16B e{proj, NPROJ, (const float*)(ws + WS_BIAS)}; pg8::gemm_phase(lds, g, S, e); }
    xcd_barrier(xbar);
    if (DBL & 4) { phase2(p, lds, 15); xcd_barrier(xbar); }
    if (DBL & 0x200) { phase2(p, lds, 4); xcd_barrier(xbar); }
    if (DBL & 0x400) { phase2(p, lds, 1); xcd_barrier(xbar); }
    phase2(p, lds, 15);
    xcd_barrier(xbar);
    if (DBL & 8) { phase3(p, lds); xcd_barrier(xbar); }
    phase3(p, lds);
    xcd_barrier(xbar);
    { pg8::Gemm g{mix, (const bf16_t*)(ws + WS_WOUT), MT, DM, DM}; SplitOrder S; S.init(DM, DM / 64, 4, G, bx);
      EpiRes e{h0, (bf16_t*)(ws + WS_R1), slab, DM / 64}; pg8::gemm_phase(lds, g, S, e); }
    xcd_barrier(xbar);
    ln_rows<true>((const bf16_t*)(ws + WS_R1), p.in[14], p.in[15], h0, nullptr, slab, 4, h0);
    xcd_barrier(xbar);
    { pg8::Gemm g{h0, (const bf16_t*)(ws + WS_WGU), MT, 2 * DFF, DM}; SplitOrder S; S.init(2 * DFF, DM / 64, 1, G, bx);
      EpiSwiglu e{act}; pg8::gemm_phase(lds, g, S, e); }
    xcd_barrier(xbar);
    { pg8::Gemm g{act, (const bf16_t*)(ws + WS_WDN), MT, DM, DFF}; SplitOrder S; S.init(DM, DFF / 64, 11, G, bx);
      EpiRes e{h0, (bf16_t*)(ws + WS_R2), slab, DFF / 64}; pg8::gemm_phase(lds, g, S, e); }
    xcd_barrier(xbar);
    ln_rows<false>((const bf16_t*)(ws + WS_R2), p.in[19], p.in[20], nullptr, p.out + O_Y, slab, 11, h0);
}

extern "C" void kernel_launch(void* const* d_in, const int* in_sizes, int n_in, void* d_out, int out_size, void* d_ws, size_t ws_size, hipStream_t stream) {
    constexpr size_t kDynLds = 131072 + 64;
    static int grid_blocks = 0;
    if (!grid_blocks) {
        if (n_in != 21 || (size_t)out_size != O_END || ws_size < WS_END3) { fprintf(stderr, "kernel_launch: unexpected shapes: n_in %d out %d ws %zu (need %zu)\n", n_in, out_size, ws_size, (size_t)WS_END3); grid_blocks = -1; return; }
        int dev = 0, cus = 0, per_cu = 0;
        hipGetDevice(&dev);
        hipDeviceGetAttribute(&cus, hipDeviceAttributeMultiprocessorCount, dev);
        if (hipFuncSetAttribute((const void*)fwd_mega, hipFuncAttributeMaxDynamicSharedMemorySize, (int)kDynLds) != hipSuccess) { fprintf(stderr, "kernel_launch: hipFuncSetAttribute failed\n"); grid_blocks = -1; return; }
        if (hipOccupancyMaxActiveBlocksPerMultiprocessor(&per_cu, (const void*)fwd_mega, 512, kDynLds) != hipSuccess || per_cu < 1) { fprintf(stderr, "kernel_launch: occupancy query failed (%d)\n", per_cu); grid_blocks = -1; return; }
        if (per_cu > 1) per_cu = 1;
        grid_blocks = cus * per_cu;
    }
    if (grid_blocks < 0) return;
    if (hipMemsetAsync((char*)d_ws + WS_BAR, 0, XCD_BAR_WORDS * 4, stream) != hipSuccess) { fprintf(stderr, "kernel_launch: memset of the barrier words failed\n"); return; }
    Params p{};
    for (int i = 0; i < 21; ++i) p.in[i] = (const float*)d_in[i];
    p.out = (float*)d_out; p.ws = (unsigned char*)d_ws;
    void* args[] = {&p};
    hipError_t e = hipLaunchCooperativeKernel((const void*)fwd_mega, dim3(grid_blocks), dim3(512), args, kDynLds, stream);
    if (e != hipSuccess) fprintf(stderr, "cooperative launch failed: %s (grid %d)\n", hipGetErrorString(e), grid_blocks);
}
```

Measured before the change: 2.160 ms.

## Batch loads in epilogues, gate scan, LN and chunk combine; tweak LDS layout

Several unrelated micro-optimisations land together. Residual loads in the GEMM epilogue are hoisted ahead of the math. The gate scan keeps gate values in registers instead of reading them from global memory twice, and its block assignment is rotated. The mLSTM intra-chunk weights are computed per thread, which drops a barrier. Chunk-state storage is made contiguous per thread and its loads are prefetched. LN slab reads are unrolled through a template parameter, and the LDS layout is enlarged so sH no longer aliases sQ. Debug repeat flags are also added; these raise LDS use, which could affect occupancy.

```diff
diff --git a/kernel.hip b/kernel.hip
--- a/kernel.hip
+++ b/kernel.hip
@@ -323,12 +323,20 @@
 #pragma unroll
                         for (int n = 0; n < 2; ++n) *(f32x4*)(sp + (size_t)(ai * 128 + m * 16) * DM + bj * 128 + 4 * n) = acc[ai][bj][m][n];
             return; }
+        u32x4 bb[2][4][2];
 #pragma unroll
         for (int ai = 0; ai < 2; ++ai)
 #pragma unroll
+            for (int m = 0; m < 4; ++m)
+#pragma unroll
+                for (int bj = 0; bj < 2; ++bj) bb[ai][m][bj] = *(const u32x4*)(base + (size_t)(row0 + ai * 128 + m * 16) * DM + col0 + bj * 128);
+        asm volatile("" ::: "memory");
+#pragma unroll
+        for (int ai = 0; ai < 2; ++ai)
+#pragma unroll
             for (int m = 0; m < 4; ++m) { const size_t off = (size_t)(row0 + ai * 128 + m * 16) * DM + col0;
 #pragma unroll
-                for (int bj = 0; bj < 2; ++bj) { const u32x4 b = *(const u32x4*)(base + off + bj * 128); const f32x4 a0 = acc[ai][bj][m][0], a1 = acc[ai][bj][m][1];
+                for (int bj = 0; bj < 2; ++bj) { const u32x4 b = bb[ai][m][bj]; const f32x4 a0 = acc[ai][bj][m][0], a1 = acc[ai][bj][m][1];
                     u32x4 w; w.x = pk2(ALPHA * bflo(b.x) + a0[0], ALPHA * bfhi(b.x) + a0[1]); w.y = pk2(ALPHA * bflo(b.y) + a0[2], ALPHA * bfhi(b.y) + a0[3]);
                     w.z = pk2(ALPHA * bflo(b.z) + a1[0], ALPHA * bfhi(b.z) + a1[1]); w.w = pk2(ALPHA * bflo(b.w) + a1[2], ALPHA * bfhi(b.w) + a1[3]);
                     *(u32x4*)(out + off + bj * 128) = w; } }
@@ -447,33 +455,32 @@
 }
 
 __device__ __forceinline__ void gate_scan(const Params& p, LAS unsigned char* lds) {
-    const int tid = fresh_tid(), lane = tid & 63, wave = tid >> 6;
+    const int tid = fresh_tid(), lane = tid & 63, wave = tid >> 6, G = gridDim.x;
     const float* gates = (const float*)(p.ws + WS_GATES); float* mtab = (float*)(p.ws + WS_MTAB); float* btab = (float*)(p.ws + WS_BTAB);
     f32x4* gtab = (f32x4*)(p.ws + WS_GTAB);
     LAS float* sA = (LAS float*)lds; LAS float* sB = sA + 128; LAS float* sM = sA + 256;
-    for (int chain = blockIdx.x; chain < 32; chain += gridDim.x) {
+    const int vb = (blockIdx.x + G - (64 % G)) % G;
+    for (int chain = vb; chain < 32; chain += G) {
         const int batch = chain >> 2, head = chain & 3;
-        for (int c = wave; c < 128; c += 8) {
-            const size_t row = (size_t)batch * SEQ + c * 64 + lane;
-            const float ig = gates[row * 8 + head], fg = gates[row * 8 + 4 + head];
-            const float b = scan_sum(logsigmoid(fg), lane); const float A = wave_max(ig - b); const float bl = __shfl(b, 63);
-            if (lane == 0) { sA[c] = A; sB[c] = bl; }
-        }
+        float ig[16], bb[16];
+#pragma unroll
+        for (int k = 0; k < 16; ++k) { const size_t row = (size_t)batch * SEQ + (wave + 8 * k) * 64 + lane; ig[k] = gates[row * 8 + head]; bb[k] = gates[row * 8 + 4 + head]; }
+#pragma unroll
+        for (int k = 0; k < 16; ++k) { bb[k] = scan_sum(logsigmoid(bb[k]), lane); const float A = wave_max(ig[k] - bb[k]); const float bl = __shfl(bb[k], 63);
+            if (lane == 0) { sA[wave + 8 * k] = A; sB[wave + 8 * k] = bl; } }
         __syncthreads();
         if (tid == 0) { float m = 0.f; mtab[chain * 132] = 0.f; sM[0] = 0.f;
             for (int c = 0; c < 128; ++c) { m = sB[c] + fmaxf(m, sA[c]); mtab[chain * 132 + c + 1] = m; sM[c + 1] = m; btab[chain * 128 + c] = sB[c]; }
             p.out[O_MP + chain] = m; }
         __syncthreads();
-        for (int c = wave; c < 128; c += 8) {
-            const size_t row = (size_t)batch * SEQ + c * 64 + lane;
-            const float ig = gates[row * 8 + head], fg = gates[row * 8 + 4 + head];
-            const float b = scan_sum(logsigmoid(fg), lane); const float a = ig - b; const float m_prev = sM[c];
-            const float M = fmaxf(m_prev, scan_max(a, lane));
-            gtab[row * 4 + head] = (f32x4){a, M, expf(m_prev - M), expf(-(b + M))};
-        }
+#pragma unroll
+        for (int k = 0; k < 16; ++k) { const int c = wave + 8 * k; const size_t row = (size_t)batch * SEQ + c * 64 + lane;
+            const float a = ig[k] - bb[k]; const float m_prev = sM[c]; const float M = fmaxf(m_prev, scan_max(a, lane));
+            gtab[row * 4 + head] = (f32x4){a, M, expf(m_prev - M), expf(-(bb[k] + M))}; }
         __syncthreads();
     }
-    for (int s = blockIdx.x * 8 + wave; s < DB * 4; s += gridDim.x * 8) {
+    const int vb2 = (blockIdx.x + G - (96 % G)) % G;
+    for (int s = vb2 * 8 + wave; s < DB * 4; s += G * 8) {
         const int b_ = s >> 2, head = s & 3; const bool valid = lane < 32; const size_t row = (size_t)MP + b_ * 32 + (lane & 31);
         const float ig = gates[row * 8 + head], fg = gates[row * 8 + 4 + head]; const float m_prev = p.in[5][s];
         const float b = scan_sum(valid ? logsigmoid(fg) : 0.f, lane); const float a = valid ? ig - b : -1e30f;
@@ -483,7 +490,8 @@
     }
 }
 
-constexpr int L_Q = 0, L_K = 17408, L_KW = 34816, L_V = 52224, L_CT = 69632, L_S = 104448, L_G = 113664;
+constexpr int L_Q = 0, L_K = 17408, L_KW = 34816, L_V = 52224, L_CT = 69632, L_S = 104448, L_G = 113664, L_H = 116512;
+constexpr int LDS_XB = 152000, LDS_TOTAL = 152064;
 typedef short s16x4 __attribute__((ext_vector_type(4)));
 __device__ __forceinline__ bf16x8 ldfrag_tr(LAS const unsigned char* base, int row0, int col0, int lane) {
     const int g = lane >> 4, q = (lane & 15) >> 2, pp = lane & 3;
@@ -500,13 +508,13 @@
     bf16_t* mix = (bf16_t*)(p.ws + WS_MIX);
     LAS unsigned short* sQ = (LAS unsigned short*)(lds + L_Q); LAS unsigned short* sK = (LAS unsigned short*)(lds + L_K);
     LAS unsigned short* sKW = (LAS unsigned short*)(lds + L_KW); LAS unsigned short* sV = (LAS unsigned short*)(lds + L_V);
-    LAS unsigned short* sS = (LAS unsigned short*)(lds + L_S); LAS float* sH = (LAS float*)(lds + L_Q);
+    LAS unsigned short* sS = (LAS unsigned short*)(lds + L_S); LAS float* sH = (LAS float*)(lds + L_H);
     LAS float* gA = (LAS float*)(lds + L_G); LAS float* gM = gA + 64; LAS float* gDec = gA + 128; LAS float* gEinv = gA + 192; LAS float* gW = gA + 256;
     LAS float* gQn = gA + 320; LAS float* gDi = gA + 384; LAS float* gN = gA + 448; LAS float* scal = gA + 576; LAS float* gNg = gA + 584;
     const bf16x8 ones = (bf16x8){0x3F80, 0x3F80, 0x3F80, 0x3F80, 0x3F80, 0x3F80, 0x3F80, 0x3F80};
     const int tok0 = tid >> 4, dsg = tid & 15;
     const int orow = tid >> 3, oseg = tid & 7;
-    u32x4 kq[2], kk[2], kv[2]; f32x4 pgt = (f32x4){0.f, 0.f, 0.f, 0.f};
+    u32x4 kq[2], kk[2], kv[2]; f32x4 pgt = (f32x4){0.f, 0.f, 0.f, 0.f}; float pa[2] = {-1e30f, -1e30f}, pml = 0.f;
     if (FULL && tid < 128) gNg[tid] = p.in[12][head * 128 + tid];
 #pragma unroll
     for (int i = 0; i < 2; ++i) { const int tok = tok0 + 32 * i; const bool valid = tok < L; const u32x4 z = (u32x4){0u, 0u, 0u, 0u};
@@ -514,12 +522,15 @@
         kk[i] = valid ? *(const u32x4*)(src + 1024) : z; kv[i] = valid ? *(const u32x4*)(src + 1536) : z;
         if (FULL) kq[i] = valid ? *(const u32x4*)(src + 512) : z; else kq[i] = z; }
     if (wave == 0 && lane < L) pgt = gtab[(size_t)(row0 + lane) * 4 + head];
+    { const float* gf = (const float*)gtab; pml = gf[((size_t)(row0 + L - 1) * 4 + head) * 4 + 1];
+#pragma unroll
+      for (int i = 0; i < 2; ++i) { const int tok = tok0 + 32 * i; if (tok < L) pa[i] = gf[((size_t)(row0 + tok) * 4 + head) * 4]; } }
 #pragma unroll 1
     for (int c = 0; c < nch; ++c) {
         const int r0 = row0 + c * 64;
         if (wave == 0) {
             const bool valid = lane < L; const float a = valid ? pgt[0] : -1e30f; const float Ml = __shfl(pgt[1], L - 1);
-            gA[lane] = a; gM[lane] = valid ? pgt[1] : Ml; gDec[lane] = valid ? pgt[2] : 0.f; gEinv[lane] = valid ? pgt[3] : 1.f; gW[lane] = valid ? __expf(a - Ml) : 0.f;
+            gA[lane] = a; gM[lane] = valid ? pgt[1] : Ml; gDec[lane] = valid ? pgt[2] : 0.f; gEinv[lane] = valid ? pgt[3] : 1.f;
             if (lane == L - 1) scal[0] = pgt[2];
         }
         if (FULL) {
@@ -535,13 +546,12 @@
 #pragma unroll
         for (int i = 0; i < 2; ++i) { const int tok = tok0 + 32 * i;
             if (FULL) { *(LAS u32x4*)(sQ + tok * 136 + dsg * 8) = kq[i]; *(LAS u32x4*)(sK + tok * 136 + dsg * 8) = kk[i]; }
-            *(LAS u32x4*)(sV + tok * 136 + dsg * 8) = kv[i]; }
-        LDS_BARRIER();
-#pragma unroll
-        for (int i = 0; i < 2; ++i) { const int tok = tok0 + 32 * i; const float w = gW[tok]; u32x4 o;
+            *(LAS u32x4*)(sV + tok * 136 + dsg * 8) = kv[i];
+            const float w = __expf(pa[i] - pml); u32x4 o;
             o.x = pk2(bflo(kk[i].x) * w, bfhi(kk[i].x) * w); o.y = pk2(bflo(kk[i].y) * w, bfhi(kk[i].y) * w);
             o.z = pk2(bflo(kk[i].z) * w, bfhi(kk[i].z) * w); o.w = pk2(bflo(kk[i].w) * w, bfhi(kk[i].w) * w);
             *(LAS u32x4*)(sKW + tok * 136 + dsg * 8) = o; }
+        LDS_BARRIER();
         if (c + 1 < nch) {
 #pragma unroll
             for (int i = 0; i < 2; ++i) { const int tok = tok0 + 32 * i;
@@ -549,6 +559,9 @@
                 kk[i] = *(const u32x4*)(src + 1024); kv[i] = *(const u32x4*)(src + 1536);
                 if (FULL) kq[i] = *(const u32x4*)(src + 512); }
             if (wave == 0) pgt = gtab[(size_t)(r0 + 64 + lane) * 4 + head];
+            { const float* gf = (const float*)gtab; pml = gf[((size_t)(r0 + 64 + L - 1) * 4 + head) * 4 + 1];
+#pragma unroll
+              for (int i = 0; i < 2; ++i) pa[i] = gf[((size_t)(r0 + 64 + tok0 + 32 * i) * 4 + head) * 4]; }
         }
         f32x4 nacc[4];
 #pragma unroll
@@ -582,7 +595,7 @@
               s += __shfl_xor(s, 1); s += __shfl_xor(s, 2); s += __shfl_xor(s, 4);
               if (oseg == 0) gQn[orow] = s; }
         }
-        LDS_BARRIER();
+        if (FULL) LDS_BARRIER();
         if (FULL) {
             const u32x4 s0 = *(LAS const u32x4*)(sS + orow * 72 + oseg * 8);
             float s = (bflo(s0.x) + bfhi(s0.x)) + (bflo(s0.y) + bfhi(s0.y)) + (bflo(s0.z) + bfhi(s0.z)) + (bflo(s0.w) + bfhi(s0.w));
@@ -633,9 +646,9 @@
                 bf16_t* mp = mix + (size_t)(r0 + orow) * DM + 512 + head * 128 + oseg * 16;
                 *(u32x4*)mp = (u32x4){ov[0], ov[1], ov[2], ov[3]}; *(u32x4*)(mp + 8) = (u32x4){ov[4], ov[5], ov[6], ov[7]};
             }
-            LDS_BARRIER();
-        }
-    }
+        }
+    }
+    LDS_BARRIER();
 }
 
 constexpr int L_PW = 34816, L_PU = 69632;
@@ -746,12 +759,11 @@
 #pragma unroll
                 for (int n = 0; n < 4; ++n) accC[i][n] = (f32x4){0.f, 0.f, 0.f, 0.f}; }
             mlstm_run<false>(p, lds, accC, accN, batch * SEQ + sc * SCN * 64, head, SCN, 64);
-#pragma unroll
-            for (int i = 0; i < 2; ++i)
-#pragma unroll
-                for (int n = 0; n < 4; ++n)
-#pragma unroll
-                    for (int j = 0; j < 4; ++j) Dst[((size_t)it * 32 + (i * 4 + n) * 4 + j) * 512 + tid] = accC[i][n][j];
+            { float* dp = Dst + ((size_t)it * 512 + tid) * 32;
+#pragma unroll
+              for (int i = 0; i < 2; ++i)
+#pragma unroll
+                  for (int n = 0; n < 4; ++n) *(f32x4*)(dp + (i * 4 + n) * 4) = accC[i][n]; }
             if (tp == 0 && l15 == 0) {
 #pragma unroll
                 for (int i = 0; i < 2; ++i) *(f32x4*)(Dn + it * 128 + 32 * st + 16 * i + 4 * l4) = accN[i]; }
@@ -802,59 +814,69 @@
         for (int i = 0; i < 2; ++i) { accN[i] = (f32x4){0.f, 0.f, 0.f, 0.f};
 #pragma unroll
             for (int n = 0; n < 4; ++n) accC[i][n] = (f32x4){0.f, 0.f, 0.f, 0.f}; }
+        f32x4 dC[2][4], dN[2];
+        if (sc > 0) {
+#pragma unroll
+            for (int i = 0; i < 2; ++i) { dN[i] = *(const f32x4*)(Dn + (chain * 7) * 128 + 32 * st + 16 * i + 4 * l4);
+#pragma unroll
+                for (int n = 0; n < 4; ++n) dC[i][n] = *(const f32x4*)(Dst + ((size_t)(chain * 7) * 512 + tid) * 32 + (i * 4 + n) * 4); } }
 #pragma unroll 1
         for (int j = 0; j < sc; ++j) {
             float Bs = 0.f;
             for (int c = 0; c < SCN; ++c) Bs += btab[chain * 128 + j * SCN + c];
             const float Wj = expf(Bs + mtab[chain * 132 + j * SCN] - mtab[chain * 132 + (j + 1) * SCN]);
-            const int item = chain * 7 + j;
-#pragma unroll
-            for (int i = 0; i < 2; ++i)
-#pragma unroll
-                for (int n = 0; n < 4; ++n)
-#pragma unroll
-                    for (int q = 0; q < 4; ++q) accC[i][n][q] = Wj * accC[i][n][q] + Dst[((size_t)item * 32 + (i * 4 + n) * 4 + q) * 512 + tid];
-#pragma unroll
-            for (int i = 0; i < 2; ++i) accN[i] = Wj * accN[i] + *(const f32x4*)(Dn + item * 128 + 32 * st + 16 * i + 4 * l4);
+#pragma unroll
+            for (int i = 0; i < 2; ++i) { accN[i] = Wj * accN[i] + dN[i];
+#pragma unroll
+                for (int n = 0; n < 4; ++n) accC[i][n] = Wj * accC[i][n] + dC[i][n]; }
+            if (j + 1 < sc) { const int item = chain * 7 + j + 1;
+#pragma unroll
+                for (int i = 0; i < 2; ++i) { dN[i] = *(const f32x4*)(Dn + item * 128 + 32 * st + 16 * i + 4 * l4);
+#pragma unroll
+                    for (int n = 0; n < 4; ++n) dC[i][n] = *(const f32x4*)(Dst + ((size_t)item * 512 + tid) * 32 + (i * 4 + n) * 4); } }
         }
         mlstm_run<true>(p, lds, accC, accN, batch * SEQ + sc * SCN * 64, head, SCN, 64);
         if (sc == 7) {
-            float* Co = p.out + O_CP + (size_t)chain * 16384;
+            const int t2 = fresh_tid(), l15b = t2 & 15, l4b = (t2 >> 4) & 3, stb = (t2 >> 6) & 3, tpb = t2 >> 8;
+            float* Co = p.out + O_CP + (size_t)chain * 16384 + (32 * stb + 4 * l4b) * 128 + 64 * tpb + l15b;
 #pragma unroll
             for (int i = 0; i < 2; ++i)
 #pragma unroll
                 for (int n = 0; n < 4; ++n)
 #pragma unroll
-                    for (int j = 0; j < 4; ++j) Co[(32 * st + 16 * i + 4 * l4 + j) * 128 + 64 * tp + 16 * n + l15] = accC[i][n][j];
-            if (tp == 0 && l15 == 0) {
-#pragma unroll
-                for (int i = 0; i < 2; ++i) *(f32x4*)(p.out + O_NP + chain * 128 + 32 * st + 16 * i + 4 * l4) = accN[i]; }
-        }
-    }
-}
-
-__device__ __forceinline__ void ln_load(const bf16_t* src, const float* slab, int S, const bf16_t* hb, int row, int lane, float4 (&v)[4]) {
+                    for (int j = 0; j < 4; ++j) Co[(16 * i + j) * 128 + 16 * n] = accC[i][n][j];
+            if (tpb == 0 && l15b == 0) {
+#pragma unroll
+                for (int i = 0; i < 2; ++i) *(f32x4*)(p.out + O_NP + chain * 128 + 32 * stb + 16 * i + 4 * l4b) = accN[i]; }
+        }
+    }
+}
+
+template <int S>
+__device__ __forceinline__ void ln_load(const bf16_t* src, const float* slab, const bf16_t* hb, int row, int lane, float4 (&v)[4]) {
     if (row >= MP) {
 #pragma unroll
         for (int i = 0; i < 4; ++i) { const int c = i * 256 + lane * 4; const u32x2 h2 = *(const u32x2*)(hb + (size_t)row * DM + c);
+            const float* sp = slab + (size_t)(row - MP) * DM + c; float4 t[S];
+#pragma unroll
+            for (int sl = 0; sl < S; ++sl) t[sl] = *(const float4*)(sp + (size_t)sl * (1024 * 1024));
             float4 a = make_float4(ALPHA * bflo(h2.x), ALPHA * bfhi(h2.x), ALPHA * bflo(h2.y), ALPHA * bfhi(h2.y));
-            const float* sp = slab + (size_t)(row - MP) * DM + c;
-#pragma unroll 1
-            for (int sl = 0; sl < S; ++sl) { const float4 t = *(const float4*)(sp + (size_t)sl * (1024 * 1024)); a.x += t.x; a.y += t.y; a.z += t.z; a.w += t.w; }
+#pragma unroll
+            for (int sl = 0; sl < S; ++sl) { a.x += t[sl].x; a.y += t[sl].y; a.z += t[sl].z; a.w += t[sl].w; }
             v[i] = a; }
     } else {
 #pragma unroll
         for (int i = 0; i < 4; ++i) { const u32x2 r = *(const u32x2*)(src + (size_t)row * DM + i * 256 + lane * 4); v[i] = make_float4(bflo(r.x), bfhi(r.x), bflo(r.y), bfhi(r.y)); } }
 }
-template <bool TO_BF16>
-__device__ __forceinline__ void ln_rows(const bf16_t* src, const float* gam, const float* bet, bf16_t* ob, float* of, const float* slab, int S, const bf16_t* hb) {
+template <bool TO_BF16, int S>
+__device__ __forceinline__ void ln_rows(const bf16_t* src, const float* gam, const float* bet, bf16_t* ob, float* of, const float* slab, const bf16_t* hb) {
     const int tid = fresh_tid(), lane = tid & 63, wave = tid >> 6, stride = gridDim.x * 8;
     int row = blockIdx.x * 8 + wave; float4 v[4];
-    if (row < MT) ln_load(src, slab, S, hb, row, lane, v);
+    if (row < MT) ln_load<S>(src, slab, hb, row, lane, v);
 #pragma unroll 1
     for (; row < MT; row += stride) {
         const int nrow = row + stride; float4 nv[4];
-        if (nrow < MT) ln_load(src, slab, S, hb, nrow, lane, nv);
+        if (nrow < MT) ln_load<S>(src, slab, hb, nrow, lane, nv);
         else {
 #pragma unroll
             for (int i = 0; i < 4; ++i) nv[i] = make_float4(0.f, 0.f, 0.f, 0.f); }
@@ -879,7 +901,7 @@
     extern __shared__ __attribute__((aligned(16))) unsigned char smem[];
     LAS unsigned char* lds = (LAS unsigned char*)smem;
     cg::grid_group grid = cg::this_grid();
-    volatile LAS unsigned* stw = (volatile LAS unsigned*)(lds + 131072);
+    volatile LAS unsigned* stw = (volatile LAS unsigned*)(lds + LDS_XB);
     if (threadIdx.x == 0) { stw[0] = 0u; stw[1] = 0u; }
     __syncthreads();
     const XcdBarrier xbar = xcd_barrier_post((unsigned*)(p.ws + WS_BAR), stw);
@@ -895,7 +917,8 @@
     phase0(p, lds);
     grid.sync();
     gate_scan(p, lds);
-    { pg8::Gemm g{h0, (const bf16_t*)(ws + WS_WIN), MT, NPROJ, DM}; SplitOrder S; S.init(NPROJ, DM / 64, 1, G, bx);
+    for (int rep_ = 0; rep_ < ((DBL & 0x1000) ? 2 : 1); ++rep_)
+    { if (rep_) xcd_barrier(xbar); pg8::Gemm g{h0, (const bf16_t*)(ws + WS_WIN), MT, NPROJ, DM}; SplitOrder S; S.init(NPROJ, DM / 64, 1, G, bx);
       EpiBf16B e{proj, NPROJ, (const float*)(ws + WS_BIAS)}; pg8::gemm_phase(lds, g, S, e); }
     xcd_barrier(xbar);
     if (DBL & 4) { phase2(p, lds, 15); xcd_barrier(xbar); }
@@ -906,22 +929,27 @@
     if (DBL & 8) { phase3(p, lds); xcd_barrier(xbar); }
     phase3(p, lds);
     xcd_barrier(xbar);
-    { pg8::Gemm g{mix, (const bf16_t*)(ws + WS_WOUT), MT, DM, DM}; SplitOrder S; S.init(DM, DM / 64, 4, G, bx);
+    for (int rep_ = 0; rep_ < ((DBL & 0x2000) ? 2 : 1); ++rep_)
+    { if (rep_) xcd_barrier(xbar); pg8::Gemm g{mix, (const bf16_t*)(ws + WS_WOUT), MT, DM, DM}; SplitOrder S; S.init(DM, DM / 64, 4, G, bx);
       EpiRes e{h0, (bf16_t*)(ws + WS_R1), slab, DM / 64}; pg8::gemm_phase(lds, g, S, e); }
     xcd_barrier(xbar);
-    ln_rows<true>((const bf16_t*)(ws + WS_R1), p.in[14], p.in[15], h0, nullptr, slab, 4, h0);
+    if (DBL & 32) { ln_rows<true, 4>((const bf16_t*)(ws + WS_R1), p.in[14], p.in[15], h0, nullptr, slab, h0); xcd_barrier(xbar); }
+    ln_rows<true, 4>((const bf16_t*)(ws + WS_R1), p.in[14], p.in[15], h0, nullptr, slab, h0);
     xcd_barrier(xbar);
-    { pg8::Gemm g{h0, (const bf16_t*)(ws + WS_WGU), MT, 2 * DFF, DM}; SplitOrder S; S.init(2 * DFF, DM / 64, 1, G, bx);
+    for (int rep_ = 0; rep_ < ((DBL & 0x4000) ? 2 : 1); ++rep_)
+    { if (rep_) xcd_barrier(xbar); pg8::Gemm g{h0, (const bf16_t*)(ws + WS_WGU), MT, 2 * DFF, DM}; SplitOrder S; S.init(2 * DFF, DM / 64, 1, G, bx);
       EpiSwiglu e{act}; pg8::gemm_phase(lds, g, S, e); }
     xcd_barrier(xbar);
-    { pg8::Gemm g{act, (const bf16_t*)(ws + WS_WDN), MT, DM, DFF}; SplitOrder S; S.init(DM, DFF / 64, 11, G, bx);
+    for (int rep_ = 0; rep_ < ((DBL & 0x8000) ? 2 : 1); ++rep_)
+    { if (rep_) xcd_barrier(xbar); pg8::Gemm g{act, (const bf16_t*)(ws + WS_WDN), MT, DM, DFF}; SplitOrder S; S.init(DM, DFF / 64, 11, G, bx);
       EpiRes e{h0, (bf16_t*)(ws + WS_R2), slab, DFF / 64}; pg8::gemm_phase(lds, g, S, e); }
     xcd_barrier(xbar);
-    ln_rows<false>((const bf16_t*)(ws + WS_R2), p.in[19], p.in[20], nullptr, p.out + O_Y, slab, 11, h0);
+    if (DBL & 0x10000) { ln_rows<false, 11>((const bf16_t*)(ws + WS_R2), p.in[19], p.in[20], nullptr, p.out + O_Y, slab, h0); xcd_barrier(xbar); }
+    ln_rows<false, 11>((const bf16_t*)(ws + WS_R2), p.in[19], p.in[20], nullptr, p.out + O_Y, slab, h0);
 }
 
 extern "C" void kernel_launch(void* const* d_in, const int* in_sizes, int n_in, void* d_out, int out_size, void* d_ws, size_t ws_size, hipStream_t stream) {
-    constexpr size_t kDynLds = 131072 + 64;
+    constexpr size_t kDynLds = LDS_TOTAL;
     static int grid_blocks = 0;
     if (!grid_blocks) {
         if (n_in != 21 || (size_t)out_size != O_END || ws_size < WS_END3) { fprintf(stderr, "kernel_launch: unexpected shapes: n_in %d out %d ws %zu (need %zu)\n", n_in, out_size, ws_size, (size_t)WS_END3); grid_blocks = -1; return; }
```

New measurement: 2.015 ms. 1.07x faster.
